# Optimization experiments

Measured on AMD Instinct MI355X. Metric: run time of the kernel, lower is better.

Reference implementation:

```python
"""Two layers of a bidirectional hybrid encoder trunk, applied with the same weights to two request groups.

Inputs:
  x_prompt (BATCH, SEQ, D_MODEL), x_sample (DEC_BATCH, DEC_SEQ, D_MODEL): residual streams
  c_prompt (BATCH, D_MODEL), c_sample (DEC_BATCH, D_MODEL): per-sequence conditioning vectors
Outputs:
  (y_prompt (BATCH, SEQ, D_MODEL), y_sample (DEC_BATCH, DEC_SEQ, D_MODEL))

Layer pattern: even layers = [2-D neighbourhood attention | multi-scale pooling] as parallel head groups,
odd layers = [windowed GQA with sink | short gated conv] as parallel head groups; each followed by a SwiGLU FFN.
All sub-layers: RMSNorm pre-norm, adaLN shift/scale/gate from c, plain residual add. Final RMSNorm.
"""
import jax, jax.numpy as jnp
from jax import lax

D_MODEL = 1024
BATCH = 4
SEQ = 4096
DEPTH = 2
DEC_BATCH = 2
DEC_SEQ = 16384

HEAD_DIM = 64
MIX_WIDTH = D_MODEL
NA_HEADS = (MIX_WIDTH // 2) // HEAD_DIM
NA_WIDTH = NA_HEADS * HEAD_DIM
GRID_W = 64
NA_WIN_ROWS = 8
NA_WIN_COLS = 16
POOL_WIDTH = MIX_WIDTH - NA_WIDTH
POOL_WINDOWS = (2, 4, 8, 16)
POOL_GROUPS = len(POOL_WINDOWS)
POOL_GROUP_DIM = POOL_WIDTH // POOL_GROUPS
EVEN_IN = 3 * NA_WIDTH + POOL_WIDTH
SWA_HEADS = 8
SWA_KV_HEADS = 2
SWA_WIDTH = SWA_HEADS * HEAD_DIM
SWA_KV_WIDTH = SWA_KV_HEADS * HEAD_DIM
SWA_WINDOW = 128
SWA_BLOCK = 128
CONV_WIDTH = MIX_WIDTH - SWA_WIDTH
CONV_K = 3
ODD_IN = SWA_WIDTH + 2 * SWA_KV_WIDTH + 3 * CONV_WIDTH
D_FF = -(-(8 * D_MODEL) // (3 * 256)) * 256
ROPE_THETA = 10000.0
EPS = 1e-6
N_EVEN = (DEPTH + 1) // 2
N_ODD = DEPTH // 2


def _rmsnorm(x, g):
    xf = x.astype(jnp.float32)
    y = xf * lax.rsqrt(jnp.mean(xf * xf, axis=-1, keepdims=True) + EPS)
    return (y * g.astype(jnp.float32)).astype(x.dtype)


def _modulate(h, shift, scale):
    return h * (1 + scale[:, None, :]) + shift[:, None, :]


def _rope(x):
    L = x.shape[1]
    inv = 1.0 / (ROPE_THETA ** (jnp.arange(0, HEAD_DIM, 2, dtype=jnp.float32) / HEAD_DIM))
    ang = jnp.arange(L, dtype=jnp.float32)[:, None] * inv[None, :]
    cos = jnp.cos(ang)[None, :, None, :]
    sin = jnp.sin(ang)[None, :, None, :]
    x1, x2 = jnp.split(x.astype(jnp.float32), 2, axis=-1)
    out = jnp.concatenate([x1 * cos - x2 * sin, x1 * sin + x2 * cos], axis=-1)
    return out.astype(x.dtype)


def _neighbourhood_attention(q, k, v, rpb):
    B, L, H, Dh = q.shape
    rows = L // GRID_W
    wr = min(NA_WIN_ROWS, rows)
    r = jnp.arange(rows)
    row_start = jnp.clip(r - wr // 2, 0, rows - wr)
    key_rows = row_start[:, None] + jnp.arange(wr)[None, :]
    cq = jnp.arange(GRID_W)
    col_start = jnp.clip(cq - NA_WIN_COLS // 2, 0, GRID_W - NA_WIN_COLS)
    kc = jnp.arange(GRID_W)
    col_ok = (kc[None, :] >= col_start[:, None]) & (kc[None, :] < col_start[:, None] + NA_WIN_COLS)
    qg = q.reshape(B, rows, GRID_W, H, Dh)
    kg = k.reshape(B, rows, GRID_W, H, Dh)[:, key_rows]
    vg = v.reshape(B, rows, GRID_W, H, Dh)[:, key_rows]
    s = jnp.einsum('brqhd,brikhd->bhrqik', qg, kg).astype(jnp.float32) * (Dh ** -0.5)
    dr = key_rows - r[:, None] + (NA_WIN_ROWS - 1)
    dc = jnp.clip(kc[None, :] - cq[:, None], -(NA_WIN_COLS - 1), NA_WIN_COLS - 1) + (NA_WIN_COLS - 1)
    bias = rpb.astype(jnp.float32)[:, dr][..., dc]
    bias = bias.transpose(0, 1, 3, 2, 4)
    s = jnp.where(col_ok[None, None, None, :, None, :], s + bias[None], -jnp.inf)
    p = jax.nn.softmax(s.reshape(B, H, rows, GRID_W, wr * GRID_W), axis=-1)
    p = p.reshape(B, H, rows, GRID_W, wr, GRID_W).astype(v.dtype)
    out = jnp.einsum('bhrqik,brikhd->brqhd', p, vg)
    return out.reshape(B, L, H * Dh)


def _multiscale_pool(u, w_grp, scale):
    B, L, _ = u.shape
    ug = u.reshape(B, L, POOL_GROUPS, POOL_GROUP_DIM)
    cs = jnp.cumsum(ug.astype(jnp.float32), axis=1)
    cs = jnp.pad(cs, ((0, 0), (1, 0), (0, 0), (0, 0)))
    t = jnp.arange(L)
    pooled = []
    for g, w in enumerate(POOL_WINDOWS):
        lo = jnp.clip(t - w // 2, 0, L)
        hi = jnp.clip(t - w // 2 + w, 0, L)
        csg = cs[:, :, g]
        cnt = (hi - lo).astype(jnp.float32)[None, :, None]
        pooled.append((csg[:, hi] - csg[:, lo]) / cnt)
    mixed = jnp.stack(pooled, axis=2) - ug.astype(jnp.float32)
    y = jnp.einsum('blgc,gce->blge', mixed.astype(u.dtype), w_grp)
    return y.reshape(B, L, POOL_WIDTH) * scale


def _window_gqa_sink(q, k, v, sink):
    B, L, Hq, Dh = q.shape
    Hkv = k.shape[2]
    G = Hq // Hkv
    nb = L // SWA_BLOCK
    qb = q.reshape(B, nb, SWA_BLOCK, Hkv, G, Dh)
    pad = ((0, 0), (SWA_BLOCK, SWA_BLOCK), (0, 0), (0, 0))
    kp = jnp.pad(k, pad)
    vp = jnp.pad(v, pad)
    idx = jnp.arange(nb)[:, None] * SWA_BLOCK + jnp.arange(3 * SWA_BLOCK)[None, :]
    kb = kp[:, idx]
    vb = vp[:, idx]
    s = jnp.einsum('bnqhgd,bnkhd->bhgnqk', qb, kb).astype(jnp.float32) * (Dh ** -0.5)
    qpos = jnp.arange(nb)[:, None] * SWA_BLOCK + jnp.arange(SWA_BLOCK)[None, :]
    kpos = idx - SWA_BLOCK
    ok = (jnp.abs(qpos[:, :, None] - kpos[:, None, :]) <= SWA_WINDOW) & (kpos >= 0)[:, None, :] & (kpos < L)[:, None, :]
    s = jnp.where(ok[None, None, None], s, -jnp.inf)
    sink_l = sink.astype(jnp.float32).reshape(Hkv, G)[None, :, :, None, None, None]
    m = jnp.maximum(jnp.max(s, axis=-1, keepdims=True), sink_l)
    e = jnp.exp(s - m)
    p = e / (jnp.sum(e, axis=-1, keepdims=True) + jnp.exp(sink_l - m))
    out = jnp.einsum('bhgnqk,bnkhd->bnqhgd', p.astype(v.dtype), vb)
    return out.reshape(B, L, Hq * Dh)


def _gated_short_conv(bg, cg, xin, w, b):
    u = cg * xin
    L = u.shape[1]
    up = jnp.pad(u, ((0, 0), (CONV_K // 2, CONV_K // 2), (0, 0)))
    conv = b
    for j in range(CONV_K):
        conv = conv + up[:, j:j + L] * w[j]
    return bg * conv


def _even_mixer(h, w_in, rpb, pool_w, pool_scale, w_out):
    B, L, _ = h.shape
    z = h @ w_in
    q, k, v, u = jnp.split(z, [NA_WIDTH, 2 * NA_WIDTH, 3 * NA_WIDTH], axis=-1)
    shp = (B, L, NA_HEADS, HEAD_DIM)
    a = _neighbourhood_attention(q.reshape(shp), k.reshape(shp), v.reshape(shp), rpb)
    p = _multiscale_pool(u, pool_w, pool_scale)
    return jnp.concatenate([a, p], axis=-1) @ w_out


def _odd_mixer(h, w_in, sink, conv_w, conv_b, w_out):
    B, L, _ = h.shape
    z = h @ w_in
    s1 = SWA_WIDTH
    s2 = s1 + SWA_KV_WIDTH
    s3 = s2 + SWA_KV_WIDTH
    s4 = s3 + CONV_WIDTH
    s5 = s4 + CONV_WIDTH
    q, k, v, bg, cg, xin = jnp.split(z, [s1, s2, s3, s4, s5], axis=-1)
    q = _rope(q.reshape(B, L, SWA_HEADS, HEAD_DIM))
    k = _rope(k.reshape(B, L, SWA_KV_HEADS, HEAD_DIM))
    v = v.reshape(B, L, SWA_KV_HEADS, HEAD_DIM)
    a = _window_gqa_sink(q, k, v, sink)
    d = _gated_short_conv(bg, cg, xin, conv_w, conv_b)
    return jnp.concatenate([a, d], axis=-1) @ w_out


def _swiglu(h, w1, w3, w2):
    return (jax.nn.silu(h @ w1) * (h @ w3)) @ w2


def _trunk(x, c, ada_w, ada_b, norm_g, final_g, ffn_w1, ffn_w3, ffn_w2,
           even_w_in, na_rpb, pool_w, pool_scale, even_w_out,
           odd_w_in, swa_sink, conv_w, conv_b, odd_w_out):
    c_act = jax.nn.silu(c)
    for i in range(DEPTH):
        mod = c_act @ ada_w[i] + ada_b[i]
        sh1, sc1, g1, sh2, sc2, g2 = jnp.split(mod, 6, axis=-1)
        h = _modulate(_rmsnorm(x, norm_g[i, 0]), sh1, sc1)
        j = i // 2
        if i % 2 == 0:
            mix = _even_mixer(h, even_w_in[j], na_rpb[j], pool_w[j], pool_scale[j], even_w_out[j])
        else:
            mix = _odd_mixer(h, odd_w_in[j], swa_sink[j], conv_w[j], conv_b[j], odd_w_out[j])
        x = x + g1[:, None, :] * mix
        h = _modulate(_rmsnorm(x, norm_g[i, 1]), sh2, sc2)
        x = x + g2[:, None, :] * _swiglu(h, ffn_w1[i], ffn_w3[i], ffn_w2[i])
    return _rmsnorm(x, final_g)


def setup_inputs(seed: int = 0) -> dict:
    key = jax.random.key(seed)
    ks = jax.random.split(key, 24)
    f32 = jnp.float32
    n = lambda k, s: jax.random.normal(k, s, dtype=f32)
    D = D_MODEL
    return {
        "x_prompt": n(ks[0], (BATCH, SEQ, D)),
        "x_sample": n(ks[1], (DEC_BATCH, DEC_SEQ, D)),
        "c_prompt": n(ks[2], (BATCH, D)),
        "c_sample": n(ks[3], (DEC_BATCH, D)),
        "ada_w": n(ks[4], (DEPTH, D, 6 * D)) * (0.5 * D ** -0.5),
        "ada_b": n(ks[5], (DEPTH, 6 * D)) * 0.01,
        "norm_g": 1.0 + 0.01 * n(ks[6], (DEPTH, 2, D)),
        "final_g": 1.0 + 0.01 * n(ks[7], (D,)),
        "ffn_w1": n(ks[8], (DEPTH, D, D_FF)) * D ** -0.5,
        "ffn_w3": n(ks[9], (DEPTH, D, D_FF)) * D ** -0.5,
        "ffn_w2": n(ks[10], (DEPTH, D_FF, D)) * D_FF ** -0.5,
        "even_w_in": n(ks[11], (N_EVEN, D, EVEN_IN)) * D ** -0.5,
        "na_rpb": n(ks[12], (N_EVEN, NA_HEADS, 2 * NA_WIN_ROWS - 1, 2 * NA_WIN_COLS - 1)) * 0.1,
        "pool_w": n(ks[13], (N_EVEN, POOL_GROUPS, POOL_GROUP_DIM, POOL_GROUP_DIM)) * POOL_GROUP_DIM ** -0.5,
        "pool_scale": 1.0 + 0.02 * n(ks[14], (N_EVEN, POOL_WIDTH)),
        "even_w_out": n(ks[15], (N_EVEN, MIX_WIDTH, D)) * MIX_WIDTH ** -0.5,
        "odd_w_in": n(ks[16], (N_ODD, D, ODD_IN)) * D ** -0.5,
        "swa_sink": n(ks[17], (N_ODD, SWA_HEADS)) * 0.5,
        "conv_w": n(ks[18], (N_ODD, CONV_K, CONV_WIDTH)) * CONV_K ** -0.5,
        "conv_b": n(ks[19], (N_ODD, CONV_WIDTH)) * 0.01,
        "odd_w_out": n(ks[20], (N_ODD, MIX_WIDTH, D)) * MIX_WIDTH ** -0.5,
    }


def reference(x_prompt, x_sample, c_prompt, c_sample, ada_w, ada_b, norm_g, final_g,
              ffn_w1, ffn_w3, ffn_w2, even_w_in, na_rpb, pool_w, pool_scale, even_w_out,
              odd_w_in, swa_sink, conv_w, conv_b, odd_w_out):
    y_prompt = _trunk(x_prompt, c_prompt, ada_w, ada_b, norm_g, final_g, ffn_w1, ffn_w3, ffn_w2,
                      even_w_in, na_rpb, pool_w, pool_scale, even_w_out,
                      odd_w_in, swa_sink, conv_w, conv_b, odd_w_out)
    y_sample = _trunk(x_sample, c_sample, ada_w, ada_b, norm_g, final_g, ffn_w1, ffn_w3, ffn_w2,
                      even_w_in, na_rpb, pool_w, pool_scale, even_w_out,
                      odd_w_in, swa_sink, conv_w, conv_b, odd_w_out)
    return (y_prompt, y_sample)
```

## Files before the change

### kernel.hip

```cpp
#include <hip/hip_runtime.h>
#include <hip/hip_cooperative_groups.h>
#include <cstdio>
#include <cstdint>
namespace cg = cooperative_groups;
namespace pg8 {
#define PG8_LAS __attribute__((address_space(3)))
typedef unsigned short bf16_t;
typedef short bf16x8 __attribute__((ext_vector_type(8)));
typedef float f32x4 __attribute__((ext_vector_type(4)));
typedef unsigned u32x4 __attribute__((ext_vector_type(4)));
constexpr int BM = 256, BK = 64, HALF = 128, HTB = HALF * BK * 2  , STAGE_BYTES = 8 * HTB, NXCD = 8, WGM = 8;

__host__ __device__ __forceinline__ int lds_byte(int r, int c) { const int st = (r >> 4) * 2 + (c >> 5), rr = r & 15, cc = c & 31, ob = rr * 64 + cc * 2; return st * 1024 + (ob ^ (((ob >> 9) & 1) << 5)); }
__host__ __device__ __forceinline__ void stage_rc(int b, int& R, int& C) { const int st = b / 1024, sb = b % 1024, swz = sb ^ (((sb >> 9) & 1) << 5); R = (st >> 1) * 16 + swz / 64; C = (st & 1) * 32 + (swz % 64) / 2; }
__host__ __device__ __forceinline__ int perm32(int rho) { const int n = rho >> 4, i = rho & 15; return 8 * (i >> 2) + 4 * n + (i & 3); }

struct Unit { int pm, pn; };
struct Gemm { const bf16_t* A; const bf16_t* Bt; int M, N, K; };

struct StaticOrder {
    int nM, nN, nwg, G, c;
    __host__ __device__ void init(int M, int N, int G_, int c_) { nM = M / BM; nN = N / BM; nwg = nM * nN; G = G_; c = c_; }
    __host__ __device__ bool next(int i, Unit& u) const {
        const long L = (long)i * G + c; if (L >= nwg) return false;
        int wgid = (int)L; { const int q = nwg / NXCD, r = nwg % NXCD, xcd = wgid % NXCD, off = wgid / NXCD; wgid = (xcd < r ? xcd * (q + 1) : r * (q + 1) + (xcd - r) * q) + off; }
        const int nig = WGM * nN, gid = wgid / nig, fm = gid * WGM, gsz = (nM - fm) < WGM ? (nM - fm) : WGM;
        u.pm = fm + ((wgid % nig) % gsz); u.pn = (wgid % nig) / gsz; return true;
    }
    __device__ __forceinline__ void a_ready(const Unit&) const {}
    __device__ __forceinline__ void done(const Unit&) const {}
};

typedef float f32x2_t __attribute__((ext_vector_type(2))); typedef __bf16 bf16x2_t __attribute__((ext_vector_type(2)));
__device__ __forceinline__ unsigned cvt_pk_bf16(float lo, float hi) { f32x2_t v = {lo, hi}; bf16x2_t b = __builtin_convertvector(v, bf16x2_t); return __builtin_bit_cast(unsigned, b); }

__device__ __forceinline__ int epi_batch(int rbase) { return rbase < 16384 ? (rbase >> 12) : 4 + ((rbase - 16384) >> 14); }
struct EpiBf16R {
    static constexpr bool PERM = true, AFTER_DRAIN = false;
    bf16_t* O; int ldc; int rope_cols; const float* cosT; const float* sinT; const float* ssq; const float* sw; int swld;
    __device__ __forceinline__ void operator()(const f32x4 (&acc)[2][2][4][2], const Unit& u, int wr, int wc, int fr, int fq) const {
        const int row0 = u.pm * BM + wr * 64 + fr; const int col0 = u.pn * BM + wc * 32 + 8 * fq;
        const float* swp = sw + (size_t)epi_batch(u.pm * BM) * swld + col0;
        f32x4 swv[2][2];
#pragma unroll
        for (int bj = 0; bj < 2; ++bj) { swv[bj][0] = *(const f32x4*)(swp + bj * HALF); swv[bj][1] = *(const f32x4*)(swp + bj * HALF + 4); }
#pragma unroll
        for (int ai = 0; ai < 2; ++ai)
#pragma unroll
            for (int m = 0; m < 4; ++m) { const int row = row0 + ai * HALF + m * 16; bf16_t* rowp = O + (size_t)row * ldc + col0; const int pos = row & (row < 16384 ? 4095 : 16383);
                const float rstd = __builtin_amdgcn_rsqf(ssq[row] * (1.0f / 1024.0f) + 1e-6f);
#pragma unroll
                for (int bj = 0; bj < 2; ++bj) { f32x4 v0 = acc[ai][bj][m][0] * rstd + swv[bj][0], v1 = acc[ai][bj][m][1] * rstd + swv[bj][1];
                    const int c = col0 + bj * HALF;
                    if (c < rope_cols) { const int i0 = (c & 63) >> 1; const f32x4 cs = *(const f32x4*)(cosT + (size_t)pos * 32 + i0), sn = *(const f32x4*)(sinT + (size_t)pos * 32 + i0);
                        f32x4 w0, w1;
                        w0[0] = v0[0] * cs[0] - v0[1] * sn[0]; w0[1] = v0[0] * sn[0] + v0[1] * cs[0];
                        w0[2] = v0[2] * cs[1] - v0[3] * sn[1]; w0[3] = v0[2] * sn[1] + v0[3] * cs[1];
                        w1[0] = v1[0] * cs[2] - v1[1] * sn[2]; w1[1] = v1[0] * sn[2] + v1[1] * cs[2];
                        w1[2] = v1[2] * cs[3] - v1[3] * sn[3]; w1[3] = v1[2] * sn[3] + v1[3] * cs[3];
                        v0 = w0; v1 = w1; }
                    u32x4 w; w.x = cvt_pk_bf16(v0[0], v0[1]); w.y = cvt_pk_bf16(v0[2], v0[3]); w.z = cvt_pk_bf16(v1[0], v1[1]); w.w = cvt_pk_bf16(v1[2], v1[3]);
                    *(u32x4*)(rowp + bj * HALF) = w; } }
    }
};
__device__ __forceinline__ float silu_f(float x) { return x * __builtin_amdgcn_rcpf(1.0f + __builtin_amdgcn_exp2f(-1.4426950408889634f * x)); }
struct EpiSwiGLU {
    static constexpr bool PERM = true, AFTER_DRAIN = false;
    bf16_t* O; int ldc; const float* ssq; const float* sw;
    __device__ __forceinline__ void operator()(const f32x4 (&acc)[2][2][4][2], const Unit& u, int wr, int wc, int fr, int fq) const {
        const int row0 = u.pm * BM + wr * 64 + fr; const int col0 = u.pn * HALF + wc * 32 + 8 * fq;
        const float* swp = sw + (size_t)epi_batch(u.pm * BM) * 5632 + u.pn * BM + wc * 32 + 8 * fq;
        const f32x4 sg0 = *(const f32x4*)(swp), sg1 = *(const f32x4*)(swp + 4), su0 = *(const f32x4*)(swp + HALF), su1 = *(const f32x4*)(swp + HALF + 4);
#pragma unroll
        for (int ai = 0; ai < 2; ++ai)
#pragma unroll
            for (int m = 0; m < 4; ++m) { const int row = row0 + ai * HALF + m * 16; bf16_t* rowp = O + (size_t)row * ldc + col0;
                const float rstd = __builtin_amdgcn_rsqf(ssq[row] * (1.0f / 1024.0f) + 1e-6f);
                const f32x4 g0 = acc[ai][0][m][0] * rstd + sg0, g1 = acc[ai][0][m][1] * rstd + sg1, u0 = acc[ai][1][m][0] * rstd + su0, u1 = acc[ai][1][m][1] * rstd + su1;
                u32x4 w; w.x = cvt_pk_bf16(silu_f(g0[0]) * u0[0], silu_f(g0[1]) * u0[1]); w.y = cvt_pk_bf16(silu_f(g0[2]) * u0[2], silu_f(g0[3]) * u0[3]);
                w.z = cvt_pk_bf16(silu_f(g1[0]) * u1[0], silu_f(g1[1]) * u1[1]); w.w = cvt_pk_bf16(silu_f(g1[2]) * u1[2], silu_f(g1[3]) * u1[3]);
                *(u32x4*)rowp = w; }
    }
};
template <bool FUSE> struct EpiRes {
    static constexpr bool PERM = false, AFTER_DRAIN = false;
    const float* srcA; const float* srcB; float* out; const float* gate;
    float* ssqn; const float* gpn; bf16_t* xg;
    __device__ __forceinline__ void operator()(const f32x4 (&acc)[2][2][4][2], const Unit& u, int wr, int wc, int fr, int fq) const {
        const int rbase = u.pm * BM; const int row0 = rbase + wr * 64 + fr, col0 = u.pn * BM + wc * 32 + 4 * fq;
        const int b = epi_batch(rbase);
        const float* src = rbase < 16384 ? srcA : srcB - (size_t)16384 * 1024;
        const float* g = gate + (size_t)b * 6144 + col0;
        f32x4 gv[2][2], gpv[2][2];
#pragma unroll
        for (int bj = 0; bj < 2; ++bj)
#pragma unroll
            for (int n = 0; n < 2; ++n) { gv[bj][n] = *(const f32x4*)(g + bj * HALF + n * 16); if (FUSE) gpv[bj][n] = *(const f32x4*)(gpn + (size_t)b * 1024 + col0 + bj * HALF + n * 16); }
#pragma unroll
        for (int ai = 0; ai < 2; ++ai)
#pragma unroll
            for (int m = 0; m < 4; ++m) { const int row = row0 + ai * HALF + m * 16; const size_t off = (size_t)row * 1024 + col0; float s2 = 0.f;
#pragma unroll
                for (int bj = 0; bj < 2; ++bj)
#pragma unroll
                    for (int n = 0; n < 2; ++n) { const f32x4 s = *(const f32x4*)(src + off + bj * HALF + n * 16); const f32x4 o = s + gv[bj][n] * acc[ai][bj][m][n]; *(f32x4*)(out + off + bj * HALF + n * 16) = o;
                        if (FUSE) { s2 += (o[0] * o[0] + o[1] * o[1]) + (o[2] * o[2] + o[3] * o[3]); const f32x4 y = o * gpv[bj][n];
                            unsigned long long w = (unsigned long long)cvt_pk_bf16(y[0], y[1]) | ((unsigned long long)cvt_pk_bf16(y[2], y[3]) << 32); *(unsigned long long*)(xg + off + bj * HALF + n * 16) = w; } }
                if (FUSE) { s2 += __shfl_xor(s2, 16); s2 += __shfl_xor(s2, 32); if (fq == 0) __hip_atomic_fetch_add(ssqn + row, s2, __ATOMIC_RELAXED, __HIP_MEMORY_SCOPE_AGENT); } }
    }
};

template <class Epi, class Sched, bool ALIGN_EPI = false, bool SP2 = false>
__device__ __forceinline__ void gemm_phase(PG8_LAS unsigned char* lds, const Gemm g, const Sched& S, const Epi& E) {
    int tid_ = threadIdx.x; asm volatile("" : "+v"(tid_));
    const int tid = tid_, wid = __builtin_amdgcn_readfirstlane(tid >> 6), lane = tid & 63, wr = wid >> 2, wc = wid & 3, fr = lane & 15, fq = lane >> 4;
    const int K = g.K, nt = K / BK;
    unsigned voffA[2], voffB[2];
#pragma unroll
    for (int i = 0; i < 2; ++i) { int R, C; stage_rc(tid * 16 + i * 8192, R, C); const int Rb = Epi::PERM ? ((R & ~31) + perm32(R & 31)) : R;
        voffA[i] = (unsigned)(R * K + C) * 2u; voffB[i] = (unsigned)(Rb * K + C) * 2u; }
    const size_t kstep = (size_t)(BK * 2);
    const size_t hstep = (size_t)HALF * K * 2;
    const size_t tstep = 2 * hstep;
    const unsigned ldsw = (unsigned)wid * 1024u;
    const int aoff = lds_byte(wr * 64 + fr, fq * 8), boff = lds_byte(wc * 32 + fr, fq * 8);
#define PG8_SA(b, h) (((b) * 2 + (h)) * HTB)
#define PG8_SB(b, h) ((4 + (b) * 2 + (h)) * HTB)
#define PG8_STAGE(bufoff, gbase, voff) do { _Pragma("unroll") for (int _i = 0; _i < 2; ++_i) \
        __builtin_amdgcn_global_load_lds((const unsigned*)((const char*)(gbase) + (voff)[_i]), (PG8_LAS unsigned*)(lds + (bufoff) + ldsw + _i * 8192), 16, 0, 0); } while (0)
#define PG8_LDA(dst, b, h) do { _Pragma("unroll") for (int m = 0; m < 4; ++m) _Pragma("unroll") for (int k = 0; k < 2; ++k) dst[m][k] = *(const PG8_LAS bf16x8*)(lds + PG8_SA(b, h) + aoff + m * 2048 + k * 1024); } while (0)
#define PG8_LDB(dst, b, h) do { _Pragma("unroll") for (int n = 0; n < 2; ++n) _Pragma("unroll") for (int k = 0; k < 2; ++k) dst[n][k] = *(const PG8_LAS bf16x8*)(lds + PG8_SB(b, h) + boff + n * 2048 + k * 1024); } while (0)
#define PG8_MMA(ai, bj, At, Bt) do { __builtin_amdgcn_s_setprio(1); _Pragma("unroll") for (int m = 0; m < 4; ++m) _Pragma("unroll") for (int n = 0; n < 2; ++n) _Pragma("unroll") for (int k = 0; k < 2; ++k) \
        acc[ai][bj][m][n] = __builtin_amdgcn_mfma_f32_16x16x32_bf16(Bt[n][k], At[m][k], acc[ai][bj][m][n], 0, 0, 0); __builtin_amdgcn_s_setprio(0); } while (0)
#define PG8_WAIT_V(n) asm volatile("s_waitcnt vmcnt(" #n ")" ::: "memory")
#define PG8_WAIT_L(n) asm volatile("s_waitcnt lgkmcnt(" #n ")" ::: "memory")
#define PG8_BAR __builtin_amdgcn_s_barrier()
#define PG8_SCHED __builtin_amdgcn_sched_barrier(0)
    Unit cur, nxt; int ui = 0;
    if (!S.next(0, cur)) return;
    f32x4 acc[2][2][4][2];
#pragma unroll
    for (int a = 0; a < 2; ++a)
#pragma unroll
        for (int b = 0; b < 2; ++b)
#pragma unroll
            for (int m = 0; m < 4; ++m)
#pragma unroll
                for (int n = 0; n < 2; ++n) acc[a][b][m][n] = (f32x4){0.f, 0.f, 0.f, 0.f};
    bf16x8 At[4][2], B0[2][2], B1[2][2];
    const char* cA = (const char*)g.A + (size_t)cur.pm * tstep; const char* cB = (const char*)g.Bt + (size_t)cur.pn * tstep;
    S.a_ready(cur);
    if constexpr (SP2) {
        PG8_STAGE(PG8_SB(0, 0), cB, voffB); PG8_STAGE(PG8_SB(0, 1), cB + hstep, voffB); PG8_STAGE(PG8_SA(0, 0), cA, voffA); PG8_STAGE(PG8_SA(0, 1), cA + hstep, voffA);
        if (wr == 1) PG8_BAR;
        PG8_WAIT_V(2); PG8_BAR;
        PG8_STAGE(PG8_SB(1, 0), cB + kstep, voffB); PG8_STAGE(PG8_SA(1, 0), cA + kstep, voffA); PG8_STAGE(PG8_SB(1, 1), cB + hstep + kstep, voffB);
        PG8_WAIT_V(6); PG8_BAR;
    } else {
        PG8_STAGE(PG8_SB(0, 0), cB, voffB); PG8_STAGE(PG8_SA(0, 0), cA, voffA); PG8_STAGE(PG8_SB(0, 1), cB + hstep, voffB); PG8_STAGE(PG8_SA(0, 1), cA + hstep, voffA);
        if (wr == 1) PG8_BAR;
        PG8_WAIT_V(4); PG8_BAR;
        PG8_STAGE(PG8_SB(1, 0), cB + kstep, voffB); PG8_STAGE(PG8_SA(1, 0), cA + kstep, voffA); PG8_STAGE(PG8_SB(1, 1), cB + hstep + kstep, voffB);
        PG8_WAIT_V(6); PG8_BAR;
    }
    for (;;) {
        const bool has_next = S.next(ui + 1, nxt);
        const char* nA = has_next ? (const char*)g.A + (size_t)nxt.pm * tstep : cA; const char* nB = has_next ? (const char*)g.Bt + (size_t)nxt.pn * tstep : cB;
        for (int t = 0; t < nt; t += 2) {
            const bool last = (t == nt - 2);
            const char* a1 = cA + (size_t)(t + 1) * kstep;
            const char* a2 = last ? nA : cA + (size_t)(t + 2) * kstep; const char* b2 = last ? nB : cB + (size_t)(t + 2) * kstep;
            const char* a3 = a2 + kstep; const char* b3 = b2 + kstep;
            if (last && has_next) S.a_ready(nxt);
            if constexpr (SP2) {
            PG8_LDB(B0, 0, 0); PG8_LDB(B1, 0, 1); PG8_SCHED; PG8_LDA(At, 0, 0); PG8_STAGE(PG8_SA(1, 1), a1 + hstep, voffA);
            PG8_WAIT_V(8); PG8_WAIT_L(0); PG8_BAR; PG8_MMA(0, 0, At, B0); PG8_MMA(0, 1, At, B1); PG8_BAR; PG8_SCHED;
            PG8_LDA(At, 0, 1); PG8_STAGE(PG8_SB(0, 0), b2, voffB); PG8_STAGE(PG8_SB(0, 1), b2 + hstep, voffB); PG8_STAGE(PG8_SA(0, 0), a2, voffA);
            PG8_WAIT_V(8); PG8_WAIT_L(0); PG8_BAR; PG8_MMA(1, 0, At, B0); PG8_MMA(1, 1, At, B1); PG8_BAR; PG8_SCHED;
            PG8_LDB(B0, 1, 0); PG8_LDB(B1, 1, 1); PG8_SCHED; PG8_LDA(At, 1, 0); PG8_STAGE(PG8_SA(0, 1), a2 + hstep, voffA);
            PG8_WAIT_V(8); PG8_WAIT_L(0); PG8_BAR; PG8_MMA(0, 0, At, B0); PG8_MMA(0, 1, At, B1); PG8_BAR; PG8_SCHED;
            PG8_LDA(At, 1, 1); PG8_STAGE(PG8_SB(1, 0), b3, voffB); PG8_STAGE(PG8_SB(1, 1), b3 + hstep, voffB); PG8_STAGE(PG8_SA(1, 0), a3, voffA);
            PG8_WAIT_V(8); PG8_WAIT_L(0); PG8_BAR; PG8_MMA(1, 0, At, B0); PG8_MMA(1, 1, At, B1); PG8_BAR; PG8_SCHED;
            } else {
            PG8_LDB(B0, 0, 0); PG8_SCHED; PG8_LDA(At, 0, 0); PG8_STAGE(PG8_SA(1, 1), a1 + hstep, voffA);
            PG8_WAIT_L(8); PG8_BAR; PG8_WAIT_L(0); PG8_MMA(0, 0, At, B0); PG8_BAR; PG8_SCHED;
            PG8_LDB(B1, 0, 1); PG8_STAGE(PG8_SB(0, 0), b2, voffB);
            PG8_BAR; PG8_WAIT_L(0); PG8_MMA(0, 1, At, B1); PG8_BAR;
            PG8_LDA(At, 0, 1); PG8_STAGE(PG8_SA(0, 0), a2, voffA);
            PG8_BAR; PG8_WAIT_L(0); PG8_MMA(1, 0, At, B0); PG8_BAR; PG8_SCHED;
            PG8_STAGE(PG8_SB(0, 1), b2 + hstep, voffB);
            PG8_WAIT_V(6); PG8_BAR; PG8_MMA(1, 1, At, B1); PG8_BAR;
            PG8_LDB(B0, 1, 0); PG8_SCHED; PG8_LDA(At, 1, 0); PG8_STAGE(PG8_SA(0, 1), a2 + hstep, voffA);
            PG8_WAIT_L(8); PG8_BAR; PG8_WAIT_L(0); PG8_MMA(0, 0, At, B0); PG8_BAR; PG8_SCHED;
            PG8_LDB(B1, 1, 1); PG8_STAGE(PG8_SB(1, 0), b3, voffB);
            PG8_BAR; PG8_WAIT_L(0); PG8_MMA(0, 1, At, B1); PG8_BAR;
            PG8_LDA(At, 1, 1); PG8_STAGE(PG8_SA(1, 0), a3, voffA);
            PG8_BAR; PG8_WAIT_L(0); PG8_MMA(1, 0, At, B0); PG8_BAR; PG8_SCHED;
            PG8_STAGE(PG8_SB(1, 1), b3 + hstep, voffB);
            PG8_WAIT_V(6); PG8_BAR; PG8_MMA(1, 1, At, B1); PG8_BAR;
            }
        }
        if constexpr (ALIGN_EPI) { if (wr == 0) PG8_BAR; }
        if constexpr (!Epi::AFTER_DRAIN) { E(acc, cur, wr, wc, fr, fq); S.done(cur); }
        if (!has_next) break;
#pragma unroll
        for (int a = 0; a < 2; ++a)
#pragma unroll
            for (int b = 0; b < 2; ++b)
#pragma unroll
                for (int m = 0; m < 4; ++m)
#pragma unroll
                    for (int n = 0; n < 2; ++n) acc[a][b][m][n] = (f32x4){0.f, 0.f, 0.f, 0.f};
        cur = nxt; cA = nA; cB = nB; ++ui;
        if constexpr (ALIGN_EPI) { if (wr == 1) PG8_BAR; }
    }
    PG8_WAIT_V(0);
    if constexpr (!ALIGN_EPI) { if (wr == 0) PG8_BAR; }
    PG8_BAR;
    if constexpr (Epi::AFTER_DRAIN) { E.fused(acc, cur, wr, wc, fr, fq, lds, wid, lane); S.done(cur); }
#undef PG8_SA
#undef PG8_SB
#undef PG8_STAGE
#undef PG8_LDA
#undef PG8_LDB
#undef PG8_MMA
#undef PG8_WAIT_V
#undef PG8_WAIT_L
#undef PG8_BAR
#undef PG8_SCHED
}
}

constexpr int D = 1024, TP = 16384, TS = 32768, T = TP + TS, LP = 4096, LS = 16384, NB = 6, DFF = 2816;
constexpr int EVEN_IN = 2048, ODD_IN = 2304;
constexpr float EPS = 1e-6f, LOG2E = 1.4426950408889634f;
constexpr int NWAVES = 8;
constexpr size_t MiB = 1u << 20;
constexpr size_t WS_MOD = 0;
constexpr size_t WS_CTL = 512 * 1024;
constexpr size_t WS_COS = 1 * MiB, WS_SIN = 3 * MiB;
constexpr size_t WS_WINE = 6 * MiB;
constexpr size_t WS_WOE = 10 * MiB;
constexpr size_t WS_WINO = 12 * MiB;
constexpr size_t WS_WOO = 17 * MiB;
constexpr size_t WS_W13 = 19 * MiB;
constexpr size_t WS_W2 = 41 * MiB;
constexpr size_t WS_PW = 52 * MiB;
constexpr size_t WS_HA = 54 * MiB;
constexpr size_t WS_ZR = 150 * MiB;
constexpr size_t WS_H2 = 414 * MiB;
constexpr size_t WS_END = 510 * MiB;
constexpr size_t WS_GP = 640 * 1024;
constexpr size_t WS_SWIN = 5 * MiB;
constexpr size_t WS_SWUP = 5 * MiB + 128 * 1024;
constexpr size_t WS_S = 53 * MiB;
constexpr int LDS_BYTES = 147456;

#define LAS __attribute__((address_space(3)))
typedef unsigned short bf16;
typedef unsigned v4u __attribute__((ext_vector_type(4)));
typedef unsigned v2u __attribute__((ext_vector_type(2)));
typedef float f32x4 __attribute__((ext_vector_type(4)));
typedef float f32x16 __attribute__((ext_vector_type(16)));
typedef short bf16x8 __attribute__((ext_vector_type(8)));
typedef short s16x4 __attribute__((ext_vector_type(4)));
#define LDS_WAIT() asm volatile("s_waitcnt lgkmcnt(0)" ::: "memory")
__device__ __forceinline__ unsigned f2bf(float f) { unsigned u = __builtin_bit_cast(unsigned, f); return (u + 0x7fffu + ((u >> 16) & 1u)) >> 16; }
__device__ __forceinline__ unsigned pk2(float lo, float hi) { return f2bf(lo) | (f2bf(hi) << 16); }
__device__ __forceinline__ float bflo(unsigned w) { return __builtin_bit_cast(float, w << 16); }
__device__ __forceinline__ float bfhi(unsigned w) { return __builtin_bit_cast(float, w & 0xffff0000u); }
__device__ __forceinline__ float wave_sum(float v) {
#pragma unroll
    for (int o = 1; o < 64; o <<= 1) v += __shfl_xor(v, o);
    return v;
}
__device__ __forceinline__ int crow(int r, int hi) { return (r & 3) + 8 * (r >> 2) + 4 * hi; }

struct Args {
    const float *x_p, *x_s, *c_p, *c_s, *ada_w, *ada_b, *norm_g, *final_g, *w1, *w3, *w2, *even_w_in, *rpb, *pool_w, *pool_scale, *even_w_out,
                *odd_w_in, *sink, *conv_w, *conv_b, *odd_w_out;
    float* out; unsigned char* ws;
};

template <class RowMap>
__device__ __forceinline__ void p0_transpose_item(const float* W, int K, int N, bf16* WT, LAS float* scr, int item, int lane, RowMap rowmap) {
    const int nblk = N / 32, kb = item / nblk, nb = item % nblk, k0 = 64 * kb, n0 = 32 * nb;
#pragma unroll 8
    for (int i = 0; i < 32; ++i) { const int kk = 2 * i + (lane >> 5); scr[kk * 33 + (lane & 31)] = W[(size_t)(k0 + kk) * N + n0 + (lane & 31)]; }
    LDS_WAIT(); asm volatile("" ::: "memory");
    const int c = lane & 7;
#pragma unroll
    for (int j = 0; j < 4; ++j) { const int n = (lane >> 3) + 8 * j; const LAS float* s = scr + (8 * c) * 33 + n;
        v4u o; o.x = pk2(s[0 * 33], s[1 * 33]); o.y = pk2(s[2 * 33], s[3 * 33]); o.z = pk2(s[4 * 33], s[5 * 33]); o.w = pk2(s[6 * 33], s[7 * 33]);
        *(v4u*)(WT + (size_t)rowmap(n0 + n) * K + k0 + 8 * c) = o; }
    LDS_WAIT(); asm volatile("" ::: "memory");
}
struct MapId { __device__ __forceinline__ int operator()(int n) const { return n; } };
struct MapRope { __device__ __forceinline__ int operator()(int n) const { if (n >= 640) return n; const int d = n & 63; return (n & ~63) + ((d & 31) << 1) + (d >> 5); } };
struct MapW1 { __device__ __forceinline__ int operator()(int n) const { return ((n >> 7) << 8) + (n & 127); } };
struct MapW3 { __device__ __forceinline__ int operator()(int n) const { return ((n >> 7) << 8) + 128 + (n & 127); } };

__device__ __forceinline__ int batch_of(int row) { return row < TP ? (row >> 12) : 4 + ((row - TP) >> 14); }

__device__ __forceinline__ void norm_row(const float* xrow, const float* gam, const float* sc, bf16* orow, float* sq, int lane) {
    const f32x4* xr = (const f32x4*)xrow + lane;
    f32x4 v[4]; float s = 0.f;
#pragma unroll
    for (int j = 0; j < 4; ++j) { v[j] = xr[64 * j]; s += (v[j].x * v[j].x + v[j].y * v[j].y) + (v[j].z * v[j].z + v[j].w * v[j].w); }
    s = wave_sum(s); if (lane == 0) *sq = s;
    unsigned long long* o8 = (unsigned long long*)orow + lane;
#pragma unroll
    for (int j = 0; j < 4; ++j) { const f32x4 g = ((const f32x4*)gam)[lane + 64 * j], a = ((const f32x4*)sc)[lane + 64 * j];
        const f32x4 y = v[j] * g * (a + 1.0f);
        o8[64 * j] = (unsigned long long)pk2(y.x, y.y) | ((unsigned long long)pk2(y.z, y.w) << 32); }
}
__device__ __forceinline__ void p1_phase(const Args& A, LAS unsigned char* lds, int tid, int lane, int wave, int G) {
    const float* mod = (const float*)(A.ws + WS_MOD);
    float* GP = (float*)(A.ws + WS_GP);
    for (int i = blockIdx.x * NWAVES * 64 + tid; i < 4 * NB * D; i += G * NWAVES * 64) { const int sidx = i / (NB * D), b = (i / D) % NB, k = i & 1023; const int l = sidx >> 1, wh = sidx & 1;
        GP[i] = A.norm_g[sidx * D + k] * (1.0f + mod[((size_t)l * NB + b) * 6144 + wh * 3072 + 1024 + k]); }
    LAS float* shv = (LAS float*)lds;
    LAS float* part = (LAS float*)(lds + 24576);
    float* SWin = (float*)(A.ws + WS_SWIN); float* SWup = (float*)(A.ws + WS_SWUP);
    for (int cb = blockIdx.x; cb < 244; cb += G) {
        const float* W; int N, n0, l, wh, kind; int r = cb;
        if (r < 32) { kind = 0; l = 0; wh = 0; W = A.even_w_in; N = EVEN_IN; n0 = r * 64; }
        else if (r < 68) { r -= 32; kind = 1; l = 1; wh = 0; W = A.odd_w_in; N = ODD_IN; n0 = r * 64; }
        else { r -= 68; const int q = r / 44; l = q >> 1; kind = 2 + (q & 1); wh = 1; W = (kind == 2 ? A.w1 : A.w3) + (size_t)l * D * DFF; N = DFF; n0 = (r % 44) * 64; }
        __syncthreads();
        for (int i = tid; i < NB * D; i += NWAVES * 64) { const int b = i >> 10, k = i & 1023; shv[i] = mod[((size_t)l * NB + b) * 6144 + wh * 3072 + k]; }
        __syncthreads();
        const int n = n0 + lane; const float* w = W + n; float acc[NB] = {0.f, 0.f, 0.f, 0.f, 0.f, 0.f}; const int k0 = wave * 128;
#pragma unroll 16
        for (int k = 0; k < 128; ++k) { const float wv = w[(size_t)(k0 + k) * N];
#pragma unroll
            for (int b = 0; b < NB; ++b) acc[b] += shv[b * D + k0 + k] * wv; }
#pragma unroll
        for (int b = 0; b < NB; ++b) part[(wave * NB + b) * 64 + lane] = acc[b];
        __syncthreads();
        if (wave < NB) { float sm = 0.f;
#pragma unroll
            for (int w8 = 0; w8 < NWAVES; ++w8) sm += part[(w8 * NB + wave) * 64 + lane];
            const int nn = kind == 1 ? MapRope()(n) : (kind == 2 ? MapW1()(n) : (kind == 3 ? MapW3()(n) : n));
            float* dst = kind < 2 ? SWin + ((size_t)l * NB + wave) * ODD_IN : SWup + ((size_t)l * NB + wave) * 5632; dst[nn] = sm; }
    }
    __syncthreads();
    const int gw = blockIdx.x * NWAVES + wave, NGW = G * NWAVES;
    bf16* H = (bf16*)(A.ws + WS_HA); float* S0 = (float*)(A.ws + WS_S);
    for (int m = gw; m < T; m += NGW) {
        const int b = batch_of(m); const float* xrow = m < TP ? A.x_p + (size_t)m * D : A.x_s + (size_t)(m - TP) * D;
        norm_row(xrow, A.norm_g, mod + (size_t)b * 6144 + 1024, H + (size_t)m * D, S0 + m, lane);
    }
}

#define MFMA32(a, b, c) __builtin_amdgcn_mfma_f32_32x32x16_bf16((a), (b), (c), 0, 0, 0)
struct KVFrag { bf16x8 kf[4]; v4u vld[4]; };
__device__ __forceinline__ void flash_load(KVFrag& f, const bf16* Kp, const bf16* Vp, int ldz, int lane) {
    const int r32 = lane & 31, hi = lane >> 5;
#pragma unroll
    for (int ds = 0; ds < 4; ++ds) f.kf[ds] = *(const bf16x8*)(Kp + (size_t)r32 * ldz + 16 * ds + 8 * hi);
#pragma unroll
    for (int i = 0; i < 4; ++i) f.vld[i] = *(const v4u*)(Vp + (size_t)((lane >> 3) + 8 * i) * ldz + (lane & 7) * 8);
    asm volatile("" ::: "memory");
}
template <class SF>
__device__ __forceinline__ void flash_compute(const KVFrag& f, LAS unsigned char* vt, const bf16x8 (&qf)[4], float& m, float& l, f32x16 (&o)[2], int lane, const SF& sf) {
    const int hi = lane >> 5;
    f32x16 p = {};
#pragma unroll
    for (int ds = 0; ds < 4; ++ds) p = MFMA32(f.kf[ds], qf[ds], p);
#pragma unroll
    for (int i = 0; i < 4; ++i) *(LAS v4u*)(vt + ((lane >> 3) + 8 * i) * 128 + (lane & 7) * 16) = f.vld[i];
    float mx = -INFINITY;
#pragma unroll
    for (int r = 0; r < 16; ++r) { p[r] = sf(p[r], r); mx = fmaxf(mx, p[r]); }
    mx = fmaxf(mx, __shfl_xor(mx, 32));
    const float mnew = fmaxf(m, mx);
    if (__builtin_amdgcn_ballot_w64(mnew > m) != 0ull) {
        const float alpha = __builtin_amdgcn_exp2f(m - mnew); l *= alpha;
#pragma unroll
        for (int r = 0; r < 16; ++r) { o[0][r] *= alpha; o[1][r] *= alpha; }
        m = mnew;
    }
    float rs = 0.f;
#pragma unroll
    for (int r = 0; r < 16; ++r) { p[r] = __builtin_amdgcn_exp2f(p[r] - m); rs += p[r]; }
    l += rs;
    bf16x8 pb[2];
#pragma unroll
    for (int s = 0; s < 2; ++s) { v4u w; w.x = pg8::cvt_pk_bf16(p[8 * s], p[8 * s + 1]); w.y = pg8::cvt_pk_bf16(p[8 * s + 2], p[8 * s + 3]); w.z = pg8::cvt_pk_bf16(p[8 * s + 4], p[8 * s + 5]); w.w = pg8::cvt_pk_bf16(p[8 * s + 6], p[8 * s + 7]); pb[s] = __builtin_bit_cast(bf16x8, w); }
    LDS_WAIT();
    const int i16 = lane & 15, q4 = i16 >> 2, p4 = i16 & 3, blk = (lane >> 4) & 1;
#pragma unroll
    for (int dh = 0; dh < 2; ++dh)
#pragma unroll
        for (int s = 0; s < 2; ++s) {
            const LAS unsigned char* a0 = vt + (16 * s + 4 * hi + q4) * 128 + (32 * dh + 16 * blk) * 2 + 8 * p4;
            const s16x4 lo = __builtin_bit_cast(s16x4, __builtin_amdgcn_ds_read_tr16_b64_v4i16((LAS s16x4*)a0));
            const s16x4 hh = __builtin_bit_cast(s16x4, __builtin_amdgcn_ds_read_tr16_b64_v4i16((LAS s16x4*)(a0 + 8 * 128)));
            const bf16x8 vf = __builtin_shufflevector(lo, hh, 0, 1, 2, 3, 4, 5, 6, 7);
            o[dh] = MFMA32(vf, pb[s], o[dh]);
        }
    LDS_WAIT();
}
__device__ __forceinline__ void flash_store(bf16* orow, const f32x16 (&o)[2], float l, int lane) {
    const int hi = lane >> 5; const float inv = 1.0f / (l + __shfl_xor(l, 32));
#pragma unroll
    for (int dh = 0; dh < 2; ++dh)
#pragma unroll
        for (int g = 0; g < 4; ++g) { v2u w; w.x = pk2(o[dh][4 * g] * inv, o[dh][4 * g + 1] * inv); w.y = pk2(o[dh][4 * g + 2] * inv, o[dh][4 * g + 3] * inv);
            *(v2u*)(orow + 32 * dh + 8 * g + 4 * hi) = w; }
}

__device__ __forceinline__ void p0_phase(const Args& A, LAS unsigned char* lds, int tid, int lane, int wave, int G) {
    float* mod = (float*)(A.ws + WS_MOD);
    {
        LAS float* cact = (LAS float*)lds;
        LAS float* part = (LAS float*)(lds + 24576);
        for (int i = tid; i < NB * D; i += NWAVES * 64) { const int b = i >> 10, k = i & 1023; const float c = b < 4 ? A.c_p[b * D + k] : A.c_s[(b - 4) * D + k]; cact[i] = c / (1.0f + __expf(-c)); }
        __syncthreads();
        for (int cb = blockIdx.x; cb < 2 * 6144 / 64; cb += G) {
            const int layer = cb / 96, j = (cb % 96) * 64 + lane; const float* w = A.ada_w + (size_t)layer * D * 6144 + j;
            float acc[NB] = {0.f, 0.f, 0.f, 0.f, 0.f, 0.f};
            const int k0 = wave * 128;
#pragma unroll 16
            for (int k = 0; k < 128; ++k) { const float wv = w[(size_t)(k0 + k) * 6144];
#pragma unroll
                for (int b = 0; b < NB; ++b) acc[b] += cact[b * D + k0 + k] * wv; }
#pragma unroll
            for (int b = 0; b < NB; ++b) part[(wave * NB + b) * 64 + lane] = acc[b];
            __syncthreads();
            if (wave < NB) { float s = A.ada_b[layer * 6144 + j];
#pragma unroll
                for (int w8 = 0; w8 < NWAVES; ++w8) s += part[(w8 * NB + wave) * 64 + lane];
                mod[((size_t)layer * NB + wave) * 6144 + j] = s; }
            __syncthreads();
        }
    }
    const int gw = blockIdx.x * NWAVES + wave, NGW = G * NWAVES;
    { float* S = (float*)(A.ws + WS_S) + T; for (int i = blockIdx.x * NWAVES * 64 + tid; i < 3 * T; i += G * NWAVES * 64) S[i] = 0.f; }
    {
        float* cosT = (float*)(A.ws + WS_COS); float* sinT = (float*)(A.ws + WS_SIN);
        for (int i = blockIdx.x * NWAVES * 64 + tid; i < 16384 * 32; i += G * NWAVES * 64) {
            const int pos = i >> 5, k = i & 31; const float inv = 1.0f / powf(10000.0f, (float)(2 * k) / 64.0f); const float ang = (float)pos * inv;
            double s, c; sincos((double)ang, &s, &c); cosT[i] = (float)c; sinT[i] = (float)s; }
    }
    {
        LAS float* scr = (LAS float*)(lds + 65536 + wave * 8704);
        constexpr int I_WINE = 16 * 64, I_WO = 16 * 32, I_WINO = 16 * 72, I_W1 = 16 * 88, I_W2 = 44 * 32, I_PW = 2 * 4;
        constexpr int NITEMS = I_WINE + 2 * I_WO + I_WINO + 4 * I_W1 + 2 * I_W2 + 4 * I_PW;
        bf16* ws16 = (bf16*)A.ws;
        for (int it = gw; it < NITEMS; it += NGW) {
            int r = it;
            if (r < I_WINE) { p0_transpose_item(A.even_w_in, D, EVEN_IN, (bf16*)(A.ws + WS_WINE), scr, r, lane, MapId()); continue; } r -= I_WINE;
            if (r < I_WO) { p0_transpose_item(A.even_w_out, D, D, (bf16*)(A.ws + WS_WOE), scr, r, lane, MapId()); continue; } r -= I_WO;
            if (r < I_WO) { p0_transpose_item(A.odd_w_out, D, D, (bf16*)(A.ws + WS_WOO), scr, r, lane, MapId()); continue; } r -= I_WO;
            if (r < I_WINO) { p0_transpose_item(A.odd_w_in, D, ODD_IN, (bf16*)(A.ws + WS_WINO), scr, r, lane, MapRope()); continue; } r -= I_WINO;
            if (r < 2 * I_W1) { const int l = r / I_W1; p0_transpose_item(A.w1 + (size_t)l * D * DFF, D, DFF, (bf16*)(A.ws + WS_W13) + (size_t)l * 5632 * D, scr, r % I_W1, lane, MapW1()); continue; } r -= 2 * I_W1;
            if (r < 2 * I_W1) { const int l = r / I_W1; p0_transpose_item(A.w3 + (size_t)l * D * DFF, D, DFF, (bf16*)(A.ws + WS_W13) + (size_t)l * 5632 * D, scr, r % I_W1, lane, MapW3()); continue; } r -= 2 * I_W1;
            if (r < 2 * I_W2) { const int l = r / I_W2; p0_transpose_item(A.w2 + (size_t)l * DFF * D, DFF, D, (bf16*)(A.ws + WS_W2) + (size_t)l * D * DFF, scr, r % I_W2, lane, MapId()); continue; } r -= 2 * I_W2;
            { const int g = r / I_PW; p0_transpose_item(A.pool_w + (size_t)g * 128 * 128, 128, 128, (bf16*)(A.ws + WS_PW) + (size_t)g * 128 * 128, scr, r % I_PW, lane, MapId()); }
        }
        (void)ws16;
    }
}

struct SfNA { const LAS float* rp; bool rowok; int cq, cs, kc0, hi;
    __device__ __forceinline__ float operator()(float p, int r) const { const int kc = kc0 + crow(r, hi); const bool ok = rowok && (kc >= cs) && (kc < cs + 16); int dc = kc - cq + 15; dc = dc < 0 ? 0 : (dc > 30 ? 30 : dc);
        return ok ? p * (0.125f * LOG2E) + rp[dc] : -INFINITY; } };
__device__ __forceinline__ void even_mixer_phase(const Args& A, LAS unsigned char* lds, int tid, int lane, int wave, int G) {
    const bf16* Z = (const bf16*)(A.ws + WS_ZR); bf16* AO = (bf16*)(A.ws + WS_HA);
    LAS float* rpb = (LAS float*)lds;
    for (int i = tid; i < 8 * 15 * 31; i += NWAVES * 64) rpb[i] = A.rpb[i] * LOG2E;
    __syncthreads();
    LAS unsigned char* vt = lds + 16384 + wave * 4096;
    const int gw = blockIdx.x * NWAVES + wave, NGW = G * NWAVES; const int r32 = lane & 31, hi = lane >> 5;
    constexpr int NTT = T / 32;
#pragma unroll 1
    for (int it = gw; it < NTT * 8; it += NGW) {
        const int hh = it / NTT, tt = it % NTT;
        int sb, rows, rem; if (tt < 512) { sb = (tt >> 7) * LP; rows = 64; rem = tt & 127; } else { const int t2 = tt - 512; sb = TP + (t2 >> 9) * LS; rows = 256; rem = t2 & 511; }
        const int r0 = (rem >> 2) * 2, c0 = (rem & 3) * 16;
        const int rq = r0 + (r32 >> 4), cq = c0 + (r32 & 15); int cs = cq - 8; cs = cs < 0 ? 0 : (cs > 48 ? 48 : cs);
        int rsq = rq - 4; rsq = rsq < 0 ? 0 : (rsq > rows - 8 ? rows - 8 : rsq);
        int rs0 = r0 - 4; rs0 = rs0 < 0 ? 0 : (rs0 > rows - 8 ? rows - 8 : rs0); int rs1 = r0 - 3; rs1 = rs1 < 0 ? 0 : (rs1 > rows - 8 ? rows - 8 : rs1);
        const int nkr = rs1 + 8 - rs0;
        int kc0 = c0 - 8; kc0 = kc0 < 0 ? 0 : (kc0 > 32 ? 32 : kc0);
        const size_t qtok = (size_t)sb + rq * 64 + cq;
        bf16x8 qf[4];
#pragma unroll
        for (int ds = 0; ds < 4; ++ds) qf[ds] = *(const bf16x8*)(Z + qtok * EVEN_IN + hh * 64 + 16 * ds + 8 * hi);
        float m = -1e30f, l = 0.f; f32x16 o[2]; o[0] = f32x16{}; o[1] = f32x16{};
        const bf16* kbase = Z + ((size_t)sb + rs0 * 64 + kc0) * EVEN_IN + 512 + hh * 64;
        KVFrag fa, fb;
        flash_load(fa, kbase, kbase + 512, EVEN_IN, lane);
#pragma unroll 1
        for (int i = 0; i < nkr; i += 2) {
            if (i + 1 < nkr) flash_load(fb, kbase + (size_t)(i + 1) * 64 * EVEN_IN, kbase + (size_t)(i + 1) * 64 * EVEN_IN + 512, EVEN_IN, lane);
            { const int kr = rs0 + i; const bool ok = kr >= rsq && kr < rsq + 8; int dr = kr - rq + 7; dr = dr < 0 ? 0 : (dr > 14 ? 14 : dr);
              SfNA sf{rpb + (hh * 15 + dr) * 31, ok, cq, cs, kc0, hi}; flash_compute(fa, vt, qf, m, l, o, lane, sf); }
            if (i + 1 < nkr) {
                if (i + 2 < nkr) flash_load(fa, kbase + (size_t)(i + 2) * 64 * EVEN_IN, kbase + (size_t)(i + 2) * 64 * EVEN_IN + 512, EVEN_IN, lane);
                const int kr = rs0 + i + 1; const bool ok = kr >= rsq && kr < rsq + 8; int dr = kr - rq + 7; dr = dr < 0 ? 0 : (dr > 14 ? 14 : dr);
                SfNA sf{rpb + (hh * 15 + dr) * 31, ok, cq, cs, kc0, hi}; flash_compute(fb, vt, qf, m, l, o, lane, sf); }
        }
        flash_store(AO + qtok * D + hh * 64, o, l, lane);
    }
    const bf16* PW = (const bf16*)(A.ws + WS_PW);
#pragma unroll 1
    for (int it = gw; it < NTT * 4; it += NGW) {
        const int g = it / NTT, tt = it % NTT, t0 = tt * 32, w = 2 << g, half = w >> 1;
        const int L = t0 < TP ? LP : LS, pos0 = t0 & (L - 1), sb = t0 - pos0, pos = pos0 + r32;
        const int lo = pos - half < 0 ? 0 : pos - half, hiw = pos + half > L ? L : pos + half; const float rc = 1.0f / (float)(hiw - lo);
        const bf16* ub = Z + 1536 + g * 128 + 8 * hi;
        float sm[8][8];
#pragma unroll
        for (int ks = 0; ks < 8; ++ks)
#pragma unroll
            for (int e = 0; e < 8; ++e) sm[ks][e] = 0.f;
#pragma unroll 2
        for (int j = 0; j < w; ++j) { int tp = pos - half + j; const float wt = (tp >= 0 && tp < L) ? 1.0f : 0.0f; tp = tp < 0 ? 0 : (tp >= L ? L - 1 : tp);
            const bf16* up = ub + (size_t)(sb + tp) * EVEN_IN;
            v4u v[8];
#pragma unroll
            for (int ks = 0; ks < 8; ++ks) v[ks] = *(const v4u*)(up + 16 * ks);
#pragma unroll
            for (int ks = 0; ks < 8; ++ks) { sm[ks][0] += wt * bflo(v[ks].x); sm[ks][1] += wt * bfhi(v[ks].x); sm[ks][2] += wt * bflo(v[ks].y); sm[ks][3] += wt * bfhi(v[ks].y);
                sm[ks][4] += wt * bflo(v[ks].z); sm[ks][5] += wt * bfhi(v[ks].z); sm[ks][6] += wt * bflo(v[ks].w); sm[ks][7] += wt * bfhi(v[ks].w); } }
        bf16x8 bfr[8];
        { const bf16* up = ub + (size_t)(sb + pos) * EVEN_IN;
#pragma unroll
          for (int ks = 0; ks < 8; ++ks) { const v4u u = *(const v4u*)(up + 16 * ks);
            v4u mx; mx.x = pg8::cvt_pk_bf16(sm[ks][0] * rc - bflo(u.x), sm[ks][1] * rc - bfhi(u.x)); mx.y = pg8::cvt_pk_bf16(sm[ks][2] * rc - bflo(u.y), sm[ks][3] * rc - bfhi(u.y));
            mx.z = pg8::cvt_pk_bf16(sm[ks][4] * rc - bflo(u.z), sm[ks][5] * rc - bfhi(u.z)); mx.w = pg8::cvt_pk_bf16(sm[ks][6] * rc - bflo(u.w), sm[ks][7] * rc - bfhi(u.w));
            bfr[ks] = __builtin_bit_cast(bf16x8, mx); } }
#pragma unroll
        for (int et = 0; et < 4; ++et) { f32x16 acc = {};
#pragma unroll
            for (int ks = 0; ks < 8; ++ks) { const bf16x8 af = *(const bf16x8*)(PW + (size_t)g * 16384 + (size_t)(32 * et + r32) * 128 + 16 * ks + 8 * hi); acc = MFMA32(af, bfr[ks], acc); }
            bf16* orow = AO + (size_t)(t0 + r32) * D + 512 + g * 128 + 32 * et; const float* scl = A.pool_scale + g * 128 + 32 * et;
#pragma unroll
            for (int q = 0; q < 4; ++q) { const f32x4 sv = *(const f32x4*)(scl + 8 * q + 4 * hi); v2u wv; wv.x = pg8::cvt_pk_bf16(acc[4 * q] * sv.x, acc[4 * q + 1] * sv.y); wv.y = pg8::cvt_pk_bf16(acc[4 * q + 2] * sv.z, acc[4 * q + 3] * sv.w);
                *(v2u*)(orow + 8 * q + 4 * hi) = wv; } }
    }
}

struct SfSWA { int mode, qi, hi;
    __device__ __forceinline__ float operator()(float p, int r) const { const int ki = crow(r, hi); const bool ok = mode == 0 || (mode < 0 ? ki >= qi : ki <= qi); return ok ? p * (0.125f * LOG2E) : -INFINITY; } };
__device__ __forceinline__ void odd_mixer_phase(const Args& A, LAS unsigned char* lds, int tid, int lane, int wave, int G) {
    const bf16* Z = (const bf16*)(A.ws + WS_ZR); bf16* AO = (bf16*)(A.ws + WS_HA);
    LAS unsigned char* vt = lds + 16384 + wave * 4096;
    const int gw = blockIdx.x * NWAVES + wave, NGW = G * NWAVES; const int r32 = lane & 31, hi = lane >> 5;
    constexpr int NTT = T / 32;
#pragma unroll 1
    for (int it = gw; it < NTT * 8; it += NGW) {
        const int hq = it / NTT, tt = it % NTT, t0 = tt * 32, kvh = hq >> 2;
        const int L = t0 < TP ? LP : LS, pos0 = t0 & (L - 1), sb = t0 - pos0;
        bf16x8 qf[4];
#pragma unroll
        for (int ds = 0; ds < 4; ++ds) qf[ds] = *(const bf16x8*)(Z + (size_t)(t0 + r32) * ODD_IN + hq * 64 + 16 * ds + 8 * hi);
        float m = A.sink[hq] * LOG2E, l = hi == 0 ? 1.0f : 0.0f; f32x16 o[2]; o[0] = f32x16{}; o[1] = f32x16{};
        int jlo = -(pos0 >> 5); jlo = jlo < -4 ? -4 : jlo; int jhi = (L - 32 - pos0) >> 5; jhi = jhi > 4 ? 4 : jhi;
        const bf16* kbase = Z + ((size_t)sb + pos0) * ODD_IN + 512 + kvh * 64;
        KVFrag fa, fb;
        flash_load(fa, kbase + (ptrdiff_t)jlo * 32 * ODD_IN, kbase + (ptrdiff_t)jlo * 32 * ODD_IN + 128, ODD_IN, lane);
#pragma unroll 1
        for (int jt = jlo; jt <= jhi; jt += 2) {
            if (jt + 1 <= jhi) flash_load(fb, kbase + (ptrdiff_t)(jt + 1) * 32 * ODD_IN, kbase + (ptrdiff_t)(jt + 1) * 32 * ODD_IN + 128, ODD_IN, lane);
            { SfSWA sf{jt == -4 ? -1 : (jt == 4 ? 1 : 0), r32, hi}; flash_compute(fa, vt, qf, m, l, o, lane, sf); }
            if (jt + 1 <= jhi) {
                if (jt + 2 <= jhi) flash_load(fa, kbase + (ptrdiff_t)(jt + 2) * 32 * ODD_IN, kbase + (ptrdiff_t)(jt + 2) * 32 * ODD_IN + 128, ODD_IN, lane);
                SfSWA sf{jt + 1 == 4 ? 1 : 0, r32, hi}; flash_compute(fb, vt, qf, m, l, o, lane, sf); }
        }
        flash_store(AO + (size_t)(t0 + r32) * D + hq * 64, o, l, lane);
    }
    for (size_t i = (size_t)blockIdx.x * NWAVES * 64 + tid; i < (size_t)T * 64; i += (size_t)G * NWAVES * 64) {
        const int t = (int)(i >> 6), c = (int)(i & 63) * 8; const int L = t < TP ? LP : LS, pos = t & (L - 1);
        const bf16* zr = Z + (size_t)t * ODD_IN; const v4u bg = *(const v4u*)(zr + 768 + c);
        float cv[8]; { const f32x4 b0 = *(const f32x4*)(A.conv_b + c), b1 = *(const f32x4*)(A.conv_b + c + 4); cv[0] = b0.x; cv[1] = b0.y; cv[2] = b0.z; cv[3] = b0.w; cv[4] = b1.x; cv[5] = b1.y; cv[6] = b1.z; cv[7] = b1.w; }
#pragma unroll
        for (int j = 0; j < 3; ++j) { const int tp = pos + j - 1; if (tp < 0 || tp >= L) continue;
            const bf16* zp = zr + (ptrdiff_t)(j - 1) * ODD_IN; const v4u cgv = *(const v4u*)(zp + 1280 + c), xv = *(const v4u*)(zp + 1792 + c);
            const f32x4 w0 = *(const f32x4*)(A.conv_w + j * 512 + c), w1 = *(const f32x4*)(A.conv_w + j * 512 + c + 4);
            cv[0] += w0.x * (bflo(cgv.x) * bflo(xv.x)); cv[1] += w0.y * (bfhi(cgv.x) * bfhi(xv.x)); cv[2] += w0.z * (bflo(cgv.y) * bflo(xv.y)); cv[3] += w0.w * (bfhi(cgv.y) * bfhi(xv.y));
            cv[4] += w1.x * (bflo(cgv.z) * bflo(xv.z)); cv[5] += w1.y * (bfhi(cgv.z) * bfhi(xv.z)); cv[6] += w1.z * (bflo(cgv.w) * bflo(xv.w)); cv[7] += w1.w * (bfhi(cgv.w) * bfhi(xv.w)); }
        v4u o; o.x = pk2(bflo(bg.x) * cv[0], bfhi(bg.x) * cv[1]); o.y = pk2(bflo(bg.y) * cv[2], bfhi(bg.y) * cv[3]); o.z = pk2(bflo(bg.z) * cv[4], bfhi(bg.z) * cv[5]); o.w = pk2(bflo(bg.w) * cv[6], bfhi(bg.w) * cv[7]);
        *(v4u*)(AO + (size_t)t * D + 512 + c) = o;
    }
}

#define XB_TMO      128
#define XB_XCNT(j)  (256  + 64 * (j))
#define XB_XSUB(j)  (1280 + 64 * (j))
#define XB_XGEN(j)  (2304 + 64 * (j))
#define XB_TOP      3328
#define XB_TOPGEN   3392
#define XCD_BAR_WORDS 3456
#define XB_SPIN_CAP (1u << 18)

__device__ __forceinline__ unsigned xb_ld(unsigned* p)              { return __hip_atomic_load(p, __ATOMIC_RELAXED, __HIP_MEMORY_SCOPE_AGENT); }
__device__ __forceinline__ unsigned xb_add(unsigned* p, unsigned v) { return __hip_atomic_fetch_add(p, v, __ATOMIC_RELAXED, __HIP_MEMORY_SCOPE_AGENT); }
__device__ __forceinline__ unsigned xb_xcc_id() { return (unsigned)__builtin_amdgcn_s_getreg((3 << 11) | 20) & 0xFu; }
#define XB_SPIN(cond, bar) do { unsigned _sp = 0; while (cond) { __builtin_amdgcn_s_sleep(1); \
    if ((++_sp & 255u) == 0u) { if (xb_ld(&(bar)[XB_TMO])) break; if (_sp > XB_SPIN_CAP) { atomicAdd(&(bar)[XB_TMO], 1u); break; } } } } while (0)

struct XcdBarrier {
    unsigned* bar; unsigned x;
    volatile LAS unsigned* st;
};

__device__ __forceinline__ XcdBarrier xcd_barrier_post(unsigned* bar, volatile LAS unsigned* st) {
    XcdBarrier b; b.bar = bar; b.x = xb_xcc_id(); b.st = st;
    if (threadIdx.x == 0) (void)xb_add(&bar[XB_XCNT(b.x)], 1u);
    return b;
}
__device__ __forceinline__ void xcd_barrier_complete(unsigned* bar, unsigned x, unsigned& nloc, unsigned& nx) {
    const unsigned G = gridDim.x * gridDim.y * gridDim.z;
    unsigned sum, cnt, mine, sp = 0u;
    for (;;) {
        sum = 0u; cnt = 0u; mine = 0u;
#pragma unroll
        for (unsigned j = 0; j < 16; ++j) { const unsigned c = xb_ld(&bar[XB_XCNT(j)]); sum += c; cnt += (c > 0u) ? 1u : 0u; mine = (j == x) ? c : mine; }
        if (sum == G) break;
        __builtin_amdgcn_s_sleep(1);
        if ((++sp & 255u) == 0u) { if (xb_ld(&bar[XB_TMO])) break; if (sp > XB_SPIN_CAP) { atomicAdd(&bar[XB_TMO], 1u); break; } }
    }
    nloc = mine > 0u ? mine : 1u; nx = cnt > 0u ? cnt : 1u;
}

__device__ __forceinline__ void xcd_barrier(const XcdBarrier& b) {
    asm volatile("s_waitcnt vmcnt(0)" ::: "memory");
    __syncthreads();
    if (threadIdx.x == 0) {
        unsigned* bar = b.bar;
        __builtin_amdgcn_s_waitcnt(0);
        unsigned nloc = b.st[0], nx = b.st[1];
        if (nloc == 0u) { xcd_barrier_complete(bar, b.x, nloc, nx); b.st[0] = nloc; b.st[1] = nx; }
        const unsigned old = xb_add(&bar[XB_XSUB(b.x)], 1u);
        const unsigned gen = old / nloc;
        if (old + 1u == (gen + 1u) * nloc) {
            __builtin_amdgcn_fence(__ATOMIC_RELEASE, "agent");
            asm volatile("s_waitcnt vmcnt(0)" ::: "memory");
            const unsigned og = xb_add(&bar[XB_TOP], 1u);
            const unsigned tg = og / nx;
            if (og + 1u == (tg + 1u) * nx) xb_add(&bar[XB_TOPGEN], 1u);
            else XB_SPIN(xb_ld(&bar[XB_TOPGEN]) == tg, bar);
            __builtin_amdgcn_fence(__ATOMIC_ACQUIRE, "agent");
            xb_add(&bar[XB_XGEN(b.x)], 1u);
            asm volatile("s_waitcnt vmcnt(0)" ::: "memory");
        } else {
            XB_SPIN(xb_ld(&bar[XB_XGEN(b.x)]) == gen, bar);
            __builtin_amdgcn_fence(__ATOMIC_ACQUIRE, "agent");
            asm volatile("s_waitcnt vmcnt(0)" ::: "memory");
        }
    }
    __syncthreads();
}

__global__ void __launch_bounds__(NWAVES * 64, 2) hybrid_fwd(Args A) {
    extern __shared__ __attribute__((aligned(16))) unsigned char lds_raw[];
    LAS unsigned char* lds = (LAS unsigned char*)lds_raw;
    cg::grid_group grid = cg::this_grid();
    int tid = threadIdx.x, lane = tid & 63, wave = __builtin_amdgcn_readfirstlane(tid >> 6); const int G = gridDim.x;
    int gw = blockIdx.x * NWAVES + wave; const int NGW = G * NWAVES;
    float* const X = A.out; const float* const mod = (const float*)(A.ws + WS_MOD);
    bf16* const HA = (bf16*)(A.ws + WS_HA); bf16* const ZR = (bf16*)(A.ws + WS_ZR);
    const float* cosT = (const float*)(A.ws + WS_COS); const float* sinT = (const float*)(A.ws + WS_SIN);

#define RELAUNDER() do { int t_ = threadIdx.x; asm volatile("" : "+v"(t_)); tid = t_; lane = tid & 63; wave = __builtin_amdgcn_readfirstlane(tid >> 6); gw = blockIdx.x * NWAVES + wave; } while (0)
    p0_phase(A, lds, tid, lane, wave, G);
    { unsigned* bw = (unsigned*)(A.ws + WS_CTL); if (blockIdx.x == 0) for (int i = threadIdx.x; i < XCD_BAR_WORDS; i += NWAVES * 64) __hip_atomic_store(bw + i, 0u, __ATOMIC_RELAXED, __HIP_MEMORY_SCOPE_AGENT); }
    volatile LAS unsigned* bst = (volatile LAS unsigned*)(lds + 143360);
    if (threadIdx.x < 2) bst[threadIdx.x] = 0u;
    grid.sync();
    const XcdBarrier xbar = xcd_barrier_post((unsigned*)(A.ws + WS_CTL), bst);
    RELAUNDER(); p1_phase(A, lds, tid, lane, wave, G);
    xcd_barrier(xbar);
    float* const SS = (float*)(A.ws + WS_S); const float* const GP = (const float*)(A.ws + WS_GP); bf16* const H2 = (bf16*)(A.ws + WS_H2);
#pragma unroll 1
    for (int layer = 0; layer < 2; ++layer) {
        const float* srcA = layer == 0 ? A.x_p : X; const float* srcB = layer == 0 ? A.x_s : X + (size_t)TP * D;
        {
            const int N = layer == 0 ? EVEN_IN : ODD_IN;
            pg8::Gemm g{HA, (const bf16*)(A.ws + (layer == 0 ? WS_WINE : WS_WINO)), T, N, D}; pg8::StaticOrder S; S.init(T, N, G, (int)blockIdx.x);
            pg8::EpiBf16R E{ZR, N, layer == 0 ? 0 : 640, cosT, sinT, SS + (size_t)(layer * 2) * T, (const float*)(A.ws + WS_SWIN) + (size_t)layer * NB * ODD_IN, ODD_IN};
            pg8::gemm_phase<pg8::EpiBf16R, pg8::StaticOrder, true, true>(lds, g, S, E);
        }
        xcd_barrier(xbar);
        RELAUNDER();
        if (layer == 0) even_mixer_phase(A, lds, tid, lane, wave, G); else odd_mixer_phase(A, lds, tid, lane, wave, G);
        xcd_barrier(xbar);
        {
            pg8::Gemm g{HA, (const bf16*)(A.ws + (layer == 0 ? WS_WOE : WS_WOO)), T, D, D}; pg8::StaticOrder S; S.init(T, D, G, (int)blockIdx.x);
            pg8::EpiRes<true> E{srcA, srcB, X, mod + (size_t)layer * NB * 6144 + 2048, SS + (size_t)(layer * 2 + 1) * T, GP + (size_t)(layer * 2 + 1) * NB * D, H2};
            pg8::gemm_phase<pg8::EpiRes<true>, pg8::StaticOrder, true, true>(lds, g, S, E);
        }
        xcd_barrier(xbar);
        {
            pg8::Gemm g{H2, (const bf16*)(A.ws + WS_W13) + (size_t)layer * 5632 * D, T, 5632, D}; pg8::StaticOrder S; S.init(T, 5632, G, (int)blockIdx.x);
            pg8::EpiSwiGLU E{ZR, DFF, SS + (size_t)(layer * 2 + 1) * T, (const float*)(A.ws + WS_SWUP) + (size_t)layer * NB * 5632};
            pg8::gemm_phase<pg8::EpiSwiGLU, pg8::StaticOrder, true, true>(lds, g, S, E);
        }
        xcd_barrier(xbar);
        {
            pg8::Gemm g{ZR, (const bf16*)(A.ws + WS_W2) + (size_t)layer * D * DFF, T, D, DFF}; pg8::StaticOrder S; S.init(T, D, G, (int)blockIdx.x);
            if (layer == 0) { pg8::EpiRes<true> E{X, X + (size_t)TP * D, X, mod + (size_t)layer * NB * 6144 + 5120, SS + (size_t)2 * T, GP + (size_t)2 * NB * D, HA};
                pg8::gemm_phase<pg8::EpiRes<true>, pg8::StaticOrder, true, true>(lds, g, S, E); }
            else { pg8::EpiRes<false> E{X, X + (size_t)TP * D, X, mod + (size_t)layer * NB * 6144 + 5120, nullptr, nullptr, nullptr};
                pg8::gemm_phase<pg8::EpiRes<false>, pg8::StaticOrder, true, true>(lds, g, S, E); }
        }
        xcd_barrier(xbar);
    }
    RELAUNDER();
    for (int mrow = gw; mrow < T; mrow += NGW) {
        f32x4* xr = (f32x4*)(X + (size_t)mrow * D) + lane; f32x4 v[4]; float s = 0.f;
#pragma unroll
        for (int j = 0; j < 4; ++j) { v[j] = xr[64 * j]; s += (v[j].x * v[j].x + v[j].y * v[j].y) + (v[j].z * v[j].z + v[j].w * v[j].w); }
        const float rstd = 1.f / sqrtf(wave_sum(s) * (1.f / D) + EPS);
#pragma unroll
        for (int j = 0; j < 4; ++j) xr[64 * j] = (v[j] * rstd) * ((const f32x4*)A.final_g)[lane + 64 * j];
    }
}

extern "C" void kernel_launch(void* const* d_in, const int* in_sizes, int n_in, void* d_out, int out_size, void* d_ws, size_t ws_size, hipStream_t stream) {
    static int grid = 0;
    if (grid == 0) {
        if (n_in != 21 || out_size != T * D || ws_size < WS_END) { fprintf(stderr, "kernel_launch: unexpected shapes (n_in %d out %d ws %zu)\n", n_in, out_size, ws_size); grid = -1; return; }
        int dev = 0, cus = 0, per_cu = 0;
        hipGetDevice(&dev); hipDeviceGetAttribute(&cus, hipDeviceAttributeMultiprocessorCount, dev);
        hipFuncSetAttribute((const void*)hybrid_fwd, hipFuncAttributeMaxDynamicSharedMemorySize, LDS_BYTES);
        if (hipOccupancyMaxActiveBlocksPerMultiprocessor(&per_cu, (const void*)hybrid_fwd, NWAVES * 64, LDS_BYTES) != hipSuccess || per_cu < 1) per_cu = 1;
        (void)hipGetLastError();
        grid = cus * per_cu;
    }
    if (grid < 0) return;
    Args a{};
    const float** p = (const float**)&a;
    for (int i = 0; i < 21; ++i) p[i] = (const float*)d_in[i];
    a.out = (float*)d_out; a.ws = (unsigned char*)d_ws;
    void* args[] = {&a};
    hipError_t e = hipLaunchCooperativeKernel((const void*)hybrid_fwd, dim3(grid), dim3(NWAVES * 64), args, LDS_BYTES, stream);
    if (e != hipSuccess) fprintf(stderr, "cooperative launch failed: %s (grid %d)\n", hipGetErrorString(e), grid);
}
```

Before: 2.989 ms.

## Cut register pressure, software-pipeline epilogues, and process two query tiles per NA wave

Several changes land at once. Thread and wave IDs are re-derived from a hardware wave slot through an LDS table, and kernel arguments are re-read per phase instead of held live, both to reduce VGPR/SGPR pressure, with launch bounds set for two blocks per CU and the grid pinned to a compile-time constant. The GEMM epilogues prefetch the rstd, rope-table and residual loads one step ahead in double buffers. The neighbourhood-attention loop now handles two query row-pairs per wave, sharing each K/V fragment across two flash softmax states. The risks are heavier reliance on undocumented hardware register reads and a hard failure if the resident grid size differs.

```diff
diff --git a/kernel.hip b/kernel.hip
--- a/kernel.hip
+++ b/kernel.hip
@@ -3,6 +3,14 @@
 #include <cstdio>
 #include <cstdint>
 namespace cg = cooperative_groups;
+#define TID_TAB_OFF (143360 + 64)
+__device__ __forceinline__ int hw_slot() { return (int)(__builtin_amdgcn_s_getreg((5 << 11) | 4) & 63u); }
+__device__ __forceinline__ int my_lane() { unsigned z = 0u; asm volatile("" : "+v"(z)); return (int)__builtin_amdgcn_mbcnt_hi(~0u, __builtin_amdgcn_mbcnt_lo(~0u, z)); }
+__device__ __forceinline__ int my_tid() {
+    extern __shared__ __attribute__((aligned(16))) unsigned char lds_raw[];
+    const volatile __attribute__((address_space(3))) int* tab = (const volatile __attribute__((address_space(3))) int*)((__attribute__((address_space(3))) unsigned char*)lds_raw + TID_TAB_OFF);
+    const int w = __builtin_amdgcn_readfirstlane(tab[hw_slot()]); return w * 64 + my_lane();
+}
 namespace pg8 {
 #define PG8_LAS __attribute__((address_space(3)))
 typedef unsigned short bf16_t;
@@ -41,26 +49,35 @@
     __device__ __forceinline__ void operator()(const f32x4 (&acc)[2][2][4][2], const Unit& u, int wr, int wc, int fr, int fq) const {
         const int row0 = u.pm * BM + wr * 64 + fr; const int col0 = u.pn * BM + wc * 32 + 8 * fq;
         const float* swp = sw + (size_t)epi_batch(u.pm * BM) * swld + col0;
-        f32x4 swv[2][2];
+        f32x4 swv[2][2]; float sq[8];
 #pragma unroll
         for (int bj = 0; bj < 2; ++bj) { swv[bj][0] = *(const f32x4*)(swp + bj * HALF); swv[bj][1] = *(const f32x4*)(swp + bj * HALF + 4); }
 #pragma unroll
-        for (int ai = 0; ai < 2; ++ai)
-#pragma unroll
-            for (int m = 0; m < 4; ++m) { const int row = row0 + ai * HALF + m * 16; bf16_t* rowp = O + (size_t)row * ldc + col0; const int pos = row & (row < 16384 ? 4095 : 16383);
-                const float rstd = __builtin_amdgcn_rsqf(ssq[row] * (1.0f / 1024.0f) + 1e-6f);
-#pragma unroll
-                for (int bj = 0; bj < 2; ++bj) { f32x4 v0 = acc[ai][bj][m][0] * rstd + swv[bj][0], v1 = acc[ai][bj][m][1] * rstd + swv[bj][1];
-                    const int c = col0 + bj * HALF;
-                    if (c < rope_cols) { const int i0 = (c & 63) >> 1; const f32x4 cs = *(const f32x4*)(cosT + (size_t)pos * 32 + i0), sn = *(const f32x4*)(sinT + (size_t)pos * 32 + i0);
-                        f32x4 w0, w1;
-                        w0[0] = v0[0] * cs[0] - v0[1] * sn[0]; w0[1] = v0[0] * sn[0] + v0[1] * cs[0];
-                        w0[2] = v0[2] * cs[1] - v0[3] * sn[1]; w0[3] = v0[2] * sn[1] + v0[3] * cs[1];
-                        w1[0] = v1[0] * cs[2] - v1[1] * sn[2]; w1[1] = v1[0] * sn[2] + v1[1] * cs[2];
-                        w1[2] = v1[2] * cs[3] - v1[3] * sn[3]; w1[3] = v1[2] * sn[3] + v1[3] * cs[3];
-                        v0 = w0; v1 = w1; }
-                    u32x4 w; w.x = cvt_pk_bf16(v0[0], v0[1]); w.y = cvt_pk_bf16(v0[2], v0[3]); w.z = cvt_pk_bf16(v1[0], v1[1]); w.w = cvt_pk_bf16(v1[2], v1[3]);
-                    *(u32x4*)(rowp + bj * HALF) = w; } }
+        for (int rg = 0; rg < 8; ++rg) sq[rg] = ssq[row0 + (rg >> 2) * HALF + (rg & 3) * 16];
+        const bool rope0 = col0 < rope_cols, rope1 = col0 + HALF < rope_cols;
+        const int i0 = (col0 & 63) >> 1;
+        f32x4 tb[2][2];
+#define EPI_TBL(buf, rg) do { const int row_ = row0 + ((rg) >> 2) * HALF + ((rg) & 3) * 16; const size_t po_ = (size_t)(row_ & (row_ < 16384 ? 4095 : 16383)) * 32 + i0; \
+            tb[buf][0] = *(const f32x4*)(cosT + po_); tb[buf][1] = *(const f32x4*)(sinT + po_); } while (0)
+        if (rope0) EPI_TBL(0, 0);
+        asm volatile("" ::: "memory");
+#pragma unroll
+        for (int rg = 0; rg < 8; ++rg) { const int ai = rg >> 2, m = rg & 3; const int row = row0 + ai * HALF + m * 16; bf16_t* rowp = O + (size_t)row * ldc + col0;
+            if (rope0 && rg < 7) { if ((rg & 1) == 0) EPI_TBL(1, rg + 1); else EPI_TBL(0, rg + 1); }
+            asm volatile("" ::: "memory");
+            const float rstd = __builtin_amdgcn_rsqf(sq[rg] * (1.0f / 1024.0f) + 1e-6f);
+#pragma unroll
+            for (int bj = 0; bj < 2; ++bj) { f32x4 v0 = acc[ai][bj][m][0] * rstd + swv[bj][0], v1 = acc[ai][bj][m][1] * rstd + swv[bj][1];
+                if (bj == 0 ? rope0 : rope1) { const f32x4 cs = tb[rg & 1][0], sn = tb[rg & 1][1];
+                    f32x4 w0, w1;
+                    w0[0] = v0[0] * cs[0] - v0[1] * sn[0]; w0[1] = v0[0] * sn[0] + v0[1] * cs[0];
+                    w0[2] = v0[2] * cs[1] - v0[3] * sn[1]; w0[3] = v0[2] * sn[1] + v0[3] * cs[1];
+                    w1[0] = v1[0] * cs[2] - v1[1] * sn[2]; w1[1] = v1[0] * sn[2] + v1[1] * cs[2];
+                    w1[2] = v1[2] * cs[3] - v1[3] * sn[3]; w1[3] = v1[2] * sn[3] + v1[3] * cs[3];
+                    v0 = w0; v1 = w1; }
+                u32x4 w; w.x = cvt_pk_bf16(v0[0], v0[1]); w.y = cvt_pk_bf16(v0[2], v0[3]); w.z = cvt_pk_bf16(v1[0], v1[1]); w.w = cvt_pk_bf16(v1[2], v1[3]);
+                *(u32x4*)(rowp + bj * HALF) = w; } }
+#undef EPI_TBL
     }
 };
 __device__ __forceinline__ float silu_f(float x) { return x * __builtin_amdgcn_rcpf(1.0f + __builtin_amdgcn_exp2f(-1.4426950408889634f * x)); }
@@ -71,11 +88,13 @@
         const int row0 = u.pm * BM + wr * 64 + fr; const int col0 = u.pn * HALF + wc * 32 + 8 * fq;
         const float* swp = sw + (size_t)epi_batch(u.pm * BM) * 5632 + u.pn * BM + wc * 32 + 8 * fq;
         const f32x4 sg0 = *(const f32x4*)(swp), sg1 = *(const f32x4*)(swp + 4), su0 = *(const f32x4*)(swp + HALF), su1 = *(const f32x4*)(swp + HALF + 4);
-#pragma unroll
-        for (int ai = 0; ai < 2; ++ai)
-#pragma unroll
-            for (int m = 0; m < 4; ++m) { const int row = row0 + ai * HALF + m * 16; bf16_t* rowp = O + (size_t)row * ldc + col0;
-                const float rstd = __builtin_amdgcn_rsqf(ssq[row] * (1.0f / 1024.0f) + 1e-6f);
+        float sq[8];
+#pragma unroll
+        for (int rg = 0; rg < 8; ++rg) sq[rg] = ssq[row0 + (rg >> 2) * HALF + (rg & 3) * 16];
+        asm volatile("" ::: "memory");
+#pragma unroll
+        for (int rg = 0; rg < 8; ++rg) { const int ai = rg >> 2, m = rg & 3; const int row = row0 + ai * HALF + m * 16; bf16_t* rowp = O + (size_t)row * ldc + col0;
+                const float rstd = __builtin_amdgcn_rsqf(sq[rg] * (1.0f / 1024.0f) + 1e-6f);
                 const f32x4 g0 = acc[ai][0][m][0] * rstd + sg0, g1 = acc[ai][0][m][1] * rstd + sg1, u0 = acc[ai][1][m][0] * rstd + su0, u1 = acc[ai][1][m][1] * rstd + su1;
                 u32x4 w; w.x = cvt_pk_bf16(silu_f(g0[0]) * u0[0], silu_f(g0[1]) * u0[1]); w.y = cvt_pk_bf16(silu_f(g0[2]) * u0[2], silu_f(g0[3]) * u0[3]);
                 w.z = cvt_pk_bf16(silu_f(g1[0]) * u1[0], silu_f(g1[1]) * u1[1]); w.w = cvt_pk_bf16(silu_f(g1[2]) * u1[2], silu_f(g1[3]) * u1[3]);
@@ -90,29 +109,44 @@
         const int rbase = u.pm * BM; const int row0 = rbase + wr * 64 + fr, col0 = u.pn * BM + wc * 32 + 4 * fq;
         const int b = epi_batch(rbase);
         const float* src = rbase < 16384 ? srcA : srcB - (size_t)16384 * 1024;
-        const float* g = gate + (size_t)b * 6144 + col0;
-        f32x4 gv[2][2], gpv[2][2];
-#pragma unroll
-        for (int bj = 0; bj < 2; ++bj)
-#pragma unroll
-            for (int n = 0; n < 2; ++n) { gv[bj][n] = *(const f32x4*)(g + bj * HALF + n * 16); if (FUSE) gpv[bj][n] = *(const f32x4*)(gpn + (size_t)b * 1024 + col0 + bj * HALF + n * 16); }
-#pragma unroll
-        for (int ai = 0; ai < 2; ++ai)
-#pragma unroll
-            for (int m = 0; m < 4; ++m) { const int row = row0 + ai * HALF + m * 16; const size_t off = (size_t)row * 1024 + col0; float s2 = 0.f;
-#pragma unroll
-                for (int bj = 0; bj < 2; ++bj)
-#pragma unroll
-                    for (int n = 0; n < 2; ++n) { const f32x4 s = *(const f32x4*)(src + off + bj * HALF + n * 16); const f32x4 o = s + gv[bj][n] * acc[ai][bj][m][n]; *(f32x4*)(out + off + bj * HALF + n * 16) = o;
-                        if (FUSE) { s2 += (o[0] * o[0] + o[1] * o[1]) + (o[2] * o[2] + o[3] * o[3]); const f32x4 y = o * gpv[bj][n];
-                            unsigned long long w = (unsigned long long)cvt_pk_bf16(y[0], y[1]) | ((unsigned long long)cvt_pk_bf16(y[2], y[3]) << 32); *(unsigned long long*)(xg + off + bj * HALF + n * 16) = w; } }
-                if (FUSE) { s2 += __shfl_xor(s2, 16); s2 += __shfl_xor(s2, 32); if (fq == 0) __hip_atomic_fetch_add(ssqn + row, s2, __ATOMIC_RELAXED, __HIP_MEMORY_SCOPE_AGENT); } }
+        const float* g = gate + (size_t)b * 6144 + col0; const float* gp = gpn + (size_t)b * 1024 + col0;
+        const unsigned ob0 = (unsigned)(row0 * 1024 + col0) * 4u;
+        const char* srcb = (const char*)src; char* outb = (char*)out; char* xgb = (char*)xg;
+        f32x4 pre[2][8], gv[2], gpv[2]; float s2[4] = {0.f, 0.f, 0.f, 0.f};
+#define EPI_RO(ai, m, co) (ob0 + (unsigned)(((ai) * HALF + (m) * 16) * 1024 + (co)) * 4u)
+#define EPI_LD(buf, k) do { const int ai_ = (k) >> 1, cb_ = ((k) & 1) * HALF; \
+            _Pragma("unroll") for (int n = 0; n < 2; ++n) { gv[n] = *(const f32x4*)(g + cb_ + n * 16); if (FUSE) gpv[n] = *(const f32x4*)(gp + cb_ + n * 16); } \
+            _Pragma("unroll") for (int m = 0; m < 4; ++m) _Pragma("unroll") for (int n = 0; n < 2; ++n) pre[buf][m * 2 + n] = *(const f32x4*)(srcb + EPI_RO(ai_, m, cb_ + n * 16)); } while (0)
+        EPI_LD(0, 0);
+        asm volatile("" ::: "memory");
+#pragma unroll
+        for (int k = 0; k < 4; ++k) { const int ai = k >> 1, bj = k & 1, cb = bj * HALF;
+#pragma unroll
+            for (int m = 0; m < 4; ++m)
+#pragma unroll
+                for (int n = 0; n < 2; ++n) { const f32x4 o = pre[k & 1][m * 2 + n] + gv[n] * acc[ai][bj][m][n]; pre[k & 1][m * 2 + n] = o;
+                    if (FUSE) s2[m] += (o[0] * o[0] + o[1] * o[1]) + (o[2] * o[2] + o[3] * o[3]); }
+            const f32x4 gpc0 = gpv[0], gpc1 = gpv[1];
+            if (k < 3) { if ((k & 1) == 0) EPI_LD(1, k + 1); else EPI_LD(0, k + 1); }
+            asm volatile("" ::: "memory");
+#pragma unroll
+            for (int m = 0; m < 4; ++m)
+#pragma unroll
+                for (int n = 0; n < 2; ++n) { const unsigned ob = EPI_RO(ai, m, cb + n * 16); const f32x4 o = pre[k & 1][m * 2 + n];
+                    *(f32x4*)(outb + ob) = o;
+                    if (FUSE) { const f32x4 y = o * (n == 0 ? gpc0 : gpc1); *(unsigned long long*)(xgb + (ob >> 1)) = (unsigned long long)cvt_pk_bf16(y[0], y[1]) | ((unsigned long long)cvt_pk_bf16(y[2], y[3]) << 32); } }
+            if (FUSE && bj == 1) {
+#pragma unroll
+                for (int m = 0; m < 4; ++m) { float t = s2[m]; s2[m] = 0.f; t += __shfl_xor(t, 16); t += __shfl_xor(t, 32); if (fq == 0) __hip_atomic_fetch_add(ssqn + row0 + ai * HALF + m * 16, t, __ATOMIC_RELAXED, __HIP_MEMORY_SCOPE_AGENT); } }
+        }
+#undef EPI_LD
+#undef EPI_RO
     }
 };
 
 template <class Epi, class Sched, bool ALIGN_EPI = false, bool SP2 = false>
 __device__ __forceinline__ void gemm_phase(PG8_LAS unsigned char* lds, const Gemm g, const Sched& S, const Epi& E) {
-    int tid_ = threadIdx.x; asm volatile("" : "+v"(tid_));
+    int tid_ = my_tid(); asm volatile("" : "+v"(tid_));
     const int tid = tid_, wid = __builtin_amdgcn_readfirstlane(tid >> 6), lane = tid & 63, wr = wid >> 2, wc = wid & 3, fr = lane & 15, fq = lane >> 4;
     const int K = g.K, nt = K / BK;
     unsigned voffA[2], voffB[2];
@@ -234,7 +268,7 @@
 constexpr int D = 1024, TP = 16384, TS = 32768, T = TP + TS, LP = 4096, LS = 16384, NB = 6, DFF = 2816;
 constexpr int EVEN_IN = 2048, ODD_IN = 2304;
 constexpr float EPS = 1e-6f, LOG2E = 1.4426950408889634f;
-constexpr int NWAVES = 8;
+constexpr int NWAVES = 8, GRID = 256;
 constexpr size_t MiB = 1u << 20;
 constexpr size_t WS_MOD = 0;
 constexpr size_t WS_CTL = 512 * 1024;
@@ -403,6 +437,57 @@
         }
     LDS_WAIT();
 }
+struct FState { float m, l; f32x16 o[2]; };
+template <class SF>
+__device__ __forceinline__ bf16x8 flash_softmax(f32x16& p, FState& st, const SF& sf, bf16x8& pb1) {
+    float mx = -INFINITY;
+#pragma unroll
+    for (int r = 0; r < 16; ++r) { p[r] = sf(p[r], r); mx = fmaxf(mx, p[r]); }
+    mx = fmaxf(mx, __shfl_xor(mx, 32));
+    const float mnew = fmaxf(st.m, mx);
+    if (__builtin_amdgcn_ballot_w64(mnew > st.m) != 0ull) {
+        const float alpha = __builtin_amdgcn_exp2f(st.m - mnew); st.l *= alpha;
+#pragma unroll
+        for (int r = 0; r < 16; ++r) { st.o[0][r] *= alpha; st.o[1][r] *= alpha; }
+        st.m = mnew;
+    }
+    float rs = 0.f;
+#pragma unroll
+    for (int r = 0; r < 16; ++r) { p[r] = __builtin_amdgcn_exp2f(p[r] - st.m); rs += p[r]; }
+    st.l += rs;
+    v4u w0, w1;
+    w0.x = pg8::cvt_pk_bf16(p[0], p[1]); w0.y = pg8::cvt_pk_bf16(p[2], p[3]); w0.z = pg8::cvt_pk_bf16(p[4], p[5]); w0.w = pg8::cvt_pk_bf16(p[6], p[7]);
+    w1.x = pg8::cvt_pk_bf16(p[8], p[9]); w1.y = pg8::cvt_pk_bf16(p[10], p[11]); w1.z = pg8::cvt_pk_bf16(p[12], p[13]); w1.w = pg8::cvt_pk_bf16(p[14], p[15]);
+    pb1 = __builtin_bit_cast(bf16x8, w1); return __builtin_bit_cast(bf16x8, w0);
+}
+template <class SFA, class SFB>
+__device__ __forceinline__ void flash_compute2(KVFrag& f, bool has_next, const bf16* nK, const bf16* nV, int ldz, LAS unsigned char* vt, const bf16x8 (&qa)[4], const bf16x8 (&qb)[4],
+                                               FState& sa, FState& sb, int lane, const SFA& sfa, const SFB& sfb) {
+    const int hi = lane >> 5;
+    f32x16 pa = {}, pbv = {};
+#pragma unroll
+    for (int ds = 0; ds < 4; ++ds) { pa = MFMA32(f.kf[ds], qa[ds], pa); pbv = MFMA32(f.kf[ds], qb[ds], pbv); }
+#pragma unroll
+    for (int i = 0; i < 4; ++i) *(LAS v4u*)(vt + ((lane >> 3) + 8 * i) * 128 + (lane & 7) * 16) = f.vld[i];
+    if (has_next) flash_load(f, nK, nV, ldz, lane);
+    bf16x8 a0, a1, b0, b1;
+    a0 = flash_softmax(pa, sa, sfa, a1);
+    b0 = flash_softmax(pbv, sb, sfb, b1);
+    LDS_WAIT();
+    const int i16 = lane & 15, q4 = i16 >> 2, p4 = i16 & 3, blk = (lane >> 4) & 1;
+#pragma unroll
+    for (int dh = 0; dh < 2; ++dh)
+#pragma unroll
+        for (int s = 0; s < 2; ++s) {
+            const LAS unsigned char* a_ = vt + (16 * s + 4 * hi + q4) * 128 + (32 * dh + 16 * blk) * 2 + 8 * p4;
+            const s16x4 lo = __builtin_bit_cast(s16x4, __builtin_amdgcn_ds_read_tr16_b64_v4i16((LAS s16x4*)a_));
+            const s16x4 hh = __builtin_bit_cast(s16x4, __builtin_amdgcn_ds_read_tr16_b64_v4i16((LAS s16x4*)(a_ + 8 * 128)));
+            const bf16x8 vf = __builtin_shufflevector(lo, hh, 0, 1, 2, 3, 4, 5, 6, 7);
+            sa.o[dh] = MFMA32(vf, s == 0 ? a0 : a1, sa.o[dh]);
+            sb.o[dh] = MFMA32(vf, s == 0 ? b0 : b1, sb.o[dh]);
+        }
+    LDS_WAIT();
+}
 __device__ __forceinline__ void flash_store(bf16* orow, const f32x16 (&o)[2], float l, int lane) {
     const int hi = lane >> 5; const float inv = 1.0f / (l + __shfl_xor(l, 32));
 #pragma unroll
@@ -476,35 +561,34 @@
     LAS unsigned char* vt = lds + 16384 + wave * 4096;
     const int gw = blockIdx.x * NWAVES + wave, NGW = G * NWAVES; const int r32 = lane & 31, hi = lane >> 5;
     constexpr int NTT = T / 32;
+    constexpr int NQT = T / 64;
 #pragma unroll 1
-    for (int it = gw; it < NTT * 8; it += NGW) {
-        const int hh = it / NTT, tt = it % NTT;
-        int sb, rows, rem; if (tt < 512) { sb = (tt >> 7) * LP; rows = 64; rem = tt & 127; } else { const int t2 = tt - 512; sb = TP + (t2 >> 9) * LS; rows = 256; rem = t2 & 511; }
-        const int r0 = (rem >> 2) * 2, c0 = (rem & 3) * 16;
-        const int rq = r0 + (r32 >> 4), cq = c0 + (r32 & 15); int cs = cq - 8; cs = cs < 0 ? 0 : (cs > 48 ? 48 : cs);
-        int rsq = rq - 4; rsq = rsq < 0 ? 0 : (rsq > rows - 8 ? rows - 8 : rsq);
-        int rs0 = r0 - 4; rs0 = rs0 < 0 ? 0 : (rs0 > rows - 8 ? rows - 8 : rs0); int rs1 = r0 - 3; rs1 = rs1 < 0 ? 0 : (rs1 > rows - 8 ? rows - 8 : rs1);
-        const int nkr = rs1 + 8 - rs0;
+    for (int it = gw; it < NQT * 8; it += NGW) {
+        const int hh = it / NQT, tt = it % NQT;
+        int sb, rows, rem; if (tt < 256) { sb = (tt >> 6) * LP; rows = 64; rem = tt & 63; } else { const int t2 = tt - 256; sb = TP + (t2 >> 8) * LS; rows = 256; rem = t2 & 255; }
+        const int r0 = (rem >> 2) * 4, c0 = (rem & 3) * 16;
+        const int rqa = r0 + (r32 >> 4), rqb = rqa + 2, cq = c0 + (r32 & 15); int cs = cq - 8; cs = cs < 0 ? 0 : (cs > 48 ? 48 : cs);
+        int rsa = rqa - 4; rsa = rsa < 0 ? 0 : (rsa > rows - 8 ? rows - 8 : rsa); int rsb = rqb - 4; rsb = rsb < 0 ? 0 : (rsb > rows - 8 ? rows - 8 : rsb);
+        int rs0 = r0 - 4; rs0 = rs0 < 0 ? 0 : (rs0 > rows - 8 ? rows - 8 : rs0); int rs3 = r0 - 1; rs3 = rs3 < 0 ? 0 : (rs3 > rows - 8 ? rows - 8 : rs3);
+        const int nkr = rs3 + 8 - rs0;
         int kc0 = c0 - 8; kc0 = kc0 < 0 ? 0 : (kc0 > 32 ? 32 : kc0);
-        const size_t qtok = (size_t)sb + rq * 64 + cq;
-        bf16x8 qf[4];
-#pragma unroll
-        for (int ds = 0; ds < 4; ++ds) qf[ds] = *(const bf16x8*)(Z + qtok * EVEN_IN + hh * 64 + 16 * ds + 8 * hi);
-        float m = -1e30f, l = 0.f; f32x16 o[2]; o[0] = f32x16{}; o[1] = f32x16{};
+        const size_t qta = (size_t)sb + rqa * 64 + cq, qtb = qta + 128;
+        bf16x8 qa[4], qb[4];
+#pragma unroll
+        for (int ds = 0; ds < 4; ++ds) { qa[ds] = *(const bf16x8*)(Z + qta * EVEN_IN + hh * 64 + 16 * ds + 8 * hi); qb[ds] = *(const bf16x8*)(Z + qtb * EVEN_IN + hh * 64 + 16 * ds + 8 * hi); }
+        FState sa, sbs; sa.m = -1e30f; sa.l = 0.f; sa.o[0] = f32x16{}; sa.o[1] = f32x16{}; sbs.m = -1e30f; sbs.l = 0.f; sbs.o[0] = f32x16{}; sbs.o[1] = f32x16{};
         const bf16* kbase = Z + ((size_t)sb + rs0 * 64 + kc0) * EVEN_IN + 512 + hh * 64;
-        KVFrag fa, fb;
-        flash_load(fa, kbase, kbase + 512, EVEN_IN, lane);
+        KVFrag f;
+        flash_load(f, kbase, kbase + 512, EVEN_IN, lane);
 #pragma unroll 1
-        for (int i = 0; i < nkr; i += 2) {
-            if (i + 1 < nkr) flash_load(fb, kbase + (size_t)(i + 1) * 64 * EVEN_IN, kbase + (size_t)(i + 1) * 64 * EVEN_IN + 512, EVEN_IN, lane);
-            { const int kr = rs0 + i; const bool ok = kr >= rsq && kr < rsq + 8; int dr = kr - rq + 7; dr = dr < 0 ? 0 : (dr > 14 ? 14 : dr);
-              SfNA sf{rpb + (hh * 15 + dr) * 31, ok, cq, cs, kc0, hi}; flash_compute(fa, vt, qf, m, l, o, lane, sf); }
-            if (i + 1 < nkr) {
-                if (i + 2 < nkr) flash_load(fa, kbase + (size_t)(i + 2) * 64 * EVEN_IN, kbase + (size_t)(i + 2) * 64 * EVEN_IN + 512, EVEN_IN, lane);
-                const int kr = rs0 + i + 1; const bool ok = kr >= rsq && kr < rsq + 8; int dr = kr - rq + 7; dr = dr < 0 ? 0 : (dr > 14 ? 14 : dr);
-                SfNA sf{rpb + (hh * 15 + dr) * 31, ok, cq, cs, kc0, hi}; flash_compute(fb, vt, qf, m, l, o, lane, sf); }
-        }
-        flash_store(AO + qtok * D + hh * 64, o, l, lane);
+        for (int i = 0; i < nkr; ++i) {
+            const int kr = rs0 + i; const bf16* nk = kbase + (size_t)(i + 1) * 64 * EVEN_IN;
+            int dra = kr - rqa + 7; dra = dra < 0 ? 0 : (dra > 14 ? 14 : dra); int drb = kr - rqb + 7; drb = drb < 0 ? 0 : (drb > 14 ? 14 : drb);
+            SfNA sfa{rpb + (hh * 15 + dra) * 31, kr >= rsa && kr < rsa + 8, cq, cs, kc0, hi}, sfb{rpb + (hh * 15 + drb) * 31, kr >= rsb && kr < rsb + 8, cq, cs, kc0, hi};
+            flash_compute2(f, i + 1 < nkr, nk, nk + 512, EVEN_IN, vt, qa, qb, sa, sbs, lane, sfa, sfb);
+        }
+        flash_store(AO + qta * D + hh * 64, sa.o, sa.l, lane);
+        flash_store(AO + qtb * D + hh * 64, sbs.o, sbs.l, lane);
     }
     const bf16* PW = (const bf16*)(A.ws + WS_PW);
 #pragma unroll 1
@@ -553,39 +637,51 @@
     const int gw = blockIdx.x * NWAVES + wave, NGW = G * NWAVES; const int r32 = lane & 31, hi = lane >> 5;
     constexpr int NTT = T / 32;
 #pragma unroll 1
-    for (int it = gw; it < NTT * 8; it += NGW) {
-        const int hq = it / NTT, tt = it % NTT, t0 = tt * 32, kvh = hq >> 2;
+    for (int it = gw; it < NTT * 4; it += NGW) {
+        const int hp = it / NTT, tt = it % NTT, t0 = tt * 32, hq = hp * 2, kvh = hp >> 1;
         const int L = t0 < TP ? LP : LS, pos0 = t0 & (L - 1), sb = t0 - pos0;
-        bf16x8 qf[4];
-#pragma unroll
-        for (int ds = 0; ds < 4; ++ds) qf[ds] = *(const bf16x8*)(Z + (size_t)(t0 + r32) * ODD_IN + hq * 64 + 16 * ds + 8 * hi);
-        float m = A.sink[hq] * LOG2E, l = hi == 0 ? 1.0f : 0.0f; f32x16 o[2]; o[0] = f32x16{}; o[1] = f32x16{};
+        bf16x8 qa[4], qb[4];
+#pragma unroll
+        for (int ds = 0; ds < 4; ++ds) { qa[ds] = *(const bf16x8*)(Z + (size_t)(t0 + r32) * ODD_IN + hq * 64 + 16 * ds + 8 * hi); qb[ds] = *(const bf16x8*)(Z + (size_t)(t0 + r32) * ODD_IN + hq * 64 + 64 + 16 * ds + 8 * hi); }
+        FState sa, sbs; sa.m = A.sink[hq] * LOG2E; sa.l = hi == 0 ? 1.0f : 0.0f; sa.o[0] = f32x16{}; sa.o[1] = f32x16{};
+        sbs.m = A.sink[hq + 1] * LOG2E; sbs.l = hi == 0 ? 1.0f : 0.0f; sbs.o[0] = f32x16{}; sbs.o[1] = f32x16{};
         int jlo = -(pos0 >> 5); jlo = jlo < -4 ? -4 : jlo; int jhi = (L - 32 - pos0) >> 5; jhi = jhi > 4 ? 4 : jhi;
         const bf16* kbase = Z + ((size_t)sb + pos0) * ODD_IN + 512 + kvh * 64;
-        KVFrag fa, fb;
-        flash_load(fa, kbase + (ptrdiff_t)jlo * 32 * ODD_IN, kbase + (ptrdiff_t)jlo * 32 * ODD_IN + 128, ODD_IN, lane);
+        KVFrag f;
+        flash_load(f, kbase + (ptrdiff_t)jlo * 32 * ODD_IN, kbase + (ptrdiff_t)jlo * 32 * ODD_IN + 128, ODD_IN, lane);
 #pragma unroll 1
-        for (int jt = jlo; jt <= jhi; jt += 2) {
-            if (jt + 1 <= jhi) flash_load(fb, kbase + (ptrdiff_t)(jt + 1) * 32 * ODD_IN, kbase + (ptrdiff_t)(jt + 1) * 32 * ODD_IN + 128, ODD_IN, lane);
-            { SfSWA sf{jt == -4 ? -1 : (jt == 4 ? 1 : 0), r32, hi}; flash_compute(fa, vt, qf, m, l, o, lane, sf); }
-            if (jt + 1 <= jhi) {
-                if (jt + 2 <= jhi) flash_load(fa, kbase + (ptrdiff_t)(jt + 2) * 32 * ODD_IN, kbase + (ptrdiff_t)(jt + 2) * 32 * ODD_IN + 128, ODD_IN, lane);
-                SfSWA sf{jt + 1 == 4 ? 1 : 0, r32, hi}; flash_compute(fb, vt, qf, m, l, o, lane, sf); }
-        }
-        flash_store(AO + (size_t)(t0 + r32) * D + hq * 64, o, l, lane);
-    }
-    for (size_t i = (size_t)blockIdx.x * NWAVES * 64 + tid; i < (size_t)T * 64; i += (size_t)G * NWAVES * 64) {
-        const int t = (int)(i >> 6), c = (int)(i & 63) * 8; const int L = t < TP ? LP : LS, pos = t & (L - 1);
-        const bf16* zr = Z + (size_t)t * ODD_IN; const v4u bg = *(const v4u*)(zr + 768 + c);
-        float cv[8]; { const f32x4 b0 = *(const f32x4*)(A.conv_b + c), b1 = *(const f32x4*)(A.conv_b + c + 4); cv[0] = b0.x; cv[1] = b0.y; cv[2] = b0.z; cv[3] = b0.w; cv[4] = b1.x; cv[5] = b1.y; cv[6] = b1.z; cv[7] = b1.w; }
-#pragma unroll
-        for (int j = 0; j < 3; ++j) { const int tp = pos + j - 1; if (tp < 0 || tp >= L) continue;
-            const bf16* zp = zr + (ptrdiff_t)(j - 1) * ODD_IN; const v4u cgv = *(const v4u*)(zp + 1280 + c), xv = *(const v4u*)(zp + 1792 + c);
-            const f32x4 w0 = *(const f32x4*)(A.conv_w + j * 512 + c), w1 = *(const f32x4*)(A.conv_w + j * 512 + c + 4);
-            cv[0] += w0.x * (bflo(cgv.x) * bflo(xv.x)); cv[1] += w0.y * (bfhi(cgv.x) * bfhi(xv.x)); cv[2] += w0.z * (bflo(cgv.y) * bflo(xv.y)); cv[3] += w0.w * (bfhi(cgv.y) * bfhi(xv.y));
-            cv[4] += w1.x * (bflo(cgv.z) * bflo(xv.z)); cv[5] += w1.y * (bfhi(cgv.z) * bfhi(xv.z)); cv[6] += w1.z * (bflo(cgv.w) * bflo(xv.w)); cv[7] += w1.w * (bfhi(cgv.w) * bfhi(xv.w)); }
-        v4u o; o.x = pk2(bflo(bg.x) * cv[0], bfhi(bg.x) * cv[1]); o.y = pk2(bflo(bg.y) * cv[2], bfhi(bg.y) * cv[3]); o.z = pk2(bflo(bg.z) * cv[4], bfhi(bg.z) * cv[5]); o.w = pk2(bflo(bg.w) * cv[6], bfhi(bg.w) * cv[7]);
-        *(v4u*)(AO + (size_t)t * D + 512 + c) = o;
+        for (int jt = jlo; jt <= jhi; ++jt) {
+            const bf16* nk = kbase + (ptrdiff_t)(jt + 1) * 32 * ODD_IN;
+            SfSWA sf{jt == -4 ? -1 : (jt == 4 ? 1 : 0), r32, hi};
+            flash_compute2(f, jt < jhi, nk, nk + 128, ODD_IN, vt, qa, qb, sa, sbs, lane, sf, sf);
+        }
+        flash_store(AO + (size_t)(t0 + r32) * D + hq * 64, sa.o, sa.l, lane);
+        flash_store(AO + (size_t)(t0 + r32) * D + hq * 64 + 64, sbs.o, sbs.l, lane);
+    }
+    {
+        const int c = (tid & 63) * 8;
+        float wt[3][8], bs[8];
+#pragma unroll
+        for (int j = 0; j < 3; ++j) { const f32x4 w0 = *(const f32x4*)(A.conv_w + j * 512 + c), w1 = *(const f32x4*)(A.conv_w + j * 512 + c + 4);
+            wt[j][0] = w0.x; wt[j][1] = w0.y; wt[j][2] = w0.z; wt[j][3] = w0.w; wt[j][4] = w1.x; wt[j][5] = w1.y; wt[j][6] = w1.z; wt[j][7] = w1.w; }
+        { const f32x4 b0 = *(const f32x4*)(A.conv_b + c), b1 = *(const f32x4*)(A.conv_b + c + 4); bs[0] = b0.x; bs[1] = b0.y; bs[2] = b0.z; bs[3] = b0.w; bs[4] = b1.x; bs[5] = b1.y; bs[6] = b1.z; bs[7] = b1.w; }
+        const int tstride = (G * NWAVES * 64) >> 6;
+#pragma unroll 2
+        for (int t = (blockIdx.x * NWAVES * 64 + tid) >> 6; t < T; t += tstride) {
+            const int L = t < TP ? LP : LS, pos = t & (L - 1);
+            const bf16* zr = Z + (size_t)t * ODD_IN + c; const v4u bg = *(const v4u*)(zr + 768);
+            const int dm = pos > 0 ? -1 : 0, dp = pos < L - 1 ? 1 : 0; const float fm = pos > 0 ? 1.f : 0.f, fp = pos < L - 1 ? 1.f : 0.f;
+            const v4u cg0 = *(const v4u*)(zr + (ptrdiff_t)dm * ODD_IN + 1280), x0 = *(const v4u*)(zr + (ptrdiff_t)dm * ODD_IN + 1792);
+            const v4u cg1 = *(const v4u*)(zr + 1280), x1 = *(const v4u*)(zr + 1792);
+            const v4u cg2 = *(const v4u*)(zr + (ptrdiff_t)dp * ODD_IN + 1280), x2 = *(const v4u*)(zr + (ptrdiff_t)dp * ODD_IN + 1792);
+            float cv[8];
+#define CONV_E(e, lohi, comp) cv[e] = bs[e] + fm * wt[0][e] * (lohi(cg0.comp) * lohi(x0.comp)) + wt[1][e] * (lohi(cg1.comp) * lohi(x1.comp)) + fp * wt[2][e] * (lohi(cg2.comp) * lohi(x2.comp))
+            CONV_E(0, bflo, x); CONV_E(1, bfhi, x); CONV_E(2, bflo, y); CONV_E(3, bfhi, y); CONV_E(4, bflo, z); CONV_E(5, bfhi, z); CONV_E(6, bflo, w); CONV_E(7, bfhi, w);
+#undef CONV_E
+            v4u o; o.x = pg8::cvt_pk_bf16(bflo(bg.x) * cv[0], bfhi(bg.x) * cv[1]); o.y = pg8::cvt_pk_bf16(bflo(bg.y) * cv[2], bfhi(bg.y) * cv[3]);
+            o.z = pg8::cvt_pk_bf16(bflo(bg.z) * cv[4], bfhi(bg.z) * cv[5]); o.w = pg8::cvt_pk_bf16(bflo(bg.w) * cv[6], bfhi(bg.w) * cv[7]);
+            *(v4u*)(AO + (size_t)t * D + 512 + c) = o;
+        }
     }
 }
 
@@ -611,7 +707,7 @@
 
 __device__ __forceinline__ XcdBarrier xcd_barrier_post(unsigned* bar, volatile LAS unsigned* st) {
     XcdBarrier b; b.bar = bar; b.x = xb_xcc_id(); b.st = st;
-    if (threadIdx.x == 0) (void)xb_add(&bar[XB_XCNT(b.x)], 1u);
+    if (my_tid() == 0) (void)xb_add(&bar[XB_XCNT(b.x)], 1u);
     return b;
 }
 __device__ __forceinline__ void xcd_barrier_complete(unsigned* bar, unsigned x, unsigned& nloc, unsigned& nx) {
@@ -631,7 +727,7 @@
 __device__ __forceinline__ void xcd_barrier(const XcdBarrier& b) {
     asm volatile("s_waitcnt vmcnt(0)" ::: "memory");
     __syncthreads();
-    if (threadIdx.x == 0) {
+    if (my_tid() == 0) {
         unsigned* bar = b.bar;
         __builtin_amdgcn_s_waitcnt(0);
         unsigned nloc = b.st[0], nx = b.st[1];
@@ -657,69 +753,72 @@
     __syncthreads();
 }
 
-__global__ void __launch_bounds__(NWAVES * 64, 2) hybrid_fwd(Args A) {
+typedef const __attribute__((address_space(4))) Args* CArgsPtr;
+__device__ __forceinline__ CArgsPtr args_ptr() { CArgsPtr p = (CArgsPtr)__builtin_amdgcn_kernarg_segment_ptr(); asm volatile("" : "+s"(p)); return p; }
+#if defined(__HIP_DEVICE_COMPILE__)
+#define ARGS() Args A; __builtin_memcpy(&A, (const __attribute__((address_space(4))) void*)args_ptr(), sizeof(Args))
+#else
+#define ARGS() const Args A = Akern
+#endif
+#define TIDS() int tid = my_tid(); asm volatile("" : "+v"(tid)); const int lane = tid & 63, wave = __builtin_amdgcn_readfirstlane(tid >> 6); (void)lane; (void)wave
+#define GRID_BAR() do { CArgsPtr ap_ = args_ptr(); XcdBarrier xb_; xb_.bar = (unsigned*)(ap_->ws + WS_CTL); xb_.x = xb_xcc_id(); xb_.st = (volatile LAS unsigned*)(lds + 143360); xcd_barrier(xb_); } while (0)
+__global__ void __launch_bounds__(NWAVES * 64, 2) hybrid_fwd(Args Akern) {
     extern __shared__ __attribute__((aligned(16))) unsigned char lds_raw[];
     LAS unsigned char* lds = (LAS unsigned char*)lds_raw;
-    cg::grid_group grid = cg::this_grid();
-    int tid = threadIdx.x, lane = tid & 63, wave = __builtin_amdgcn_readfirstlane(tid >> 6); const int G = gridDim.x;
-    int gw = blockIdx.x * NWAVES + wave; const int NGW = G * NWAVES;
-    float* const X = A.out; const float* const mod = (const float*)(A.ws + WS_MOD);
-    bf16* const HA = (bf16*)(A.ws + WS_HA); bf16* const ZR = (bf16*)(A.ws + WS_ZR);
-    const float* cosT = (const float*)(A.ws + WS_COS); const float* sinT = (const float*)(A.ws + WS_SIN);
-
-#define RELAUNDER() do { int t_ = threadIdx.x; asm volatile("" : "+v"(t_)); tid = t_; lane = tid & 63; wave = __builtin_amdgcn_readfirstlane(tid >> 6); gw = blockIdx.x * NWAVES + wave; } while (0)
-    p0_phase(A, lds, tid, lane, wave, G);
-    { unsigned* bw = (unsigned*)(A.ws + WS_CTL); if (blockIdx.x == 0) for (int i = threadIdx.x; i < XCD_BAR_WORDS; i += NWAVES * 64) __hip_atomic_store(bw + i, 0u, __ATOMIC_RELAXED, __HIP_MEMORY_SCOPE_AGENT); }
-    volatile LAS unsigned* bst = (volatile LAS unsigned*)(lds + 143360);
-    if (threadIdx.x < 2) bst[threadIdx.x] = 0u;
-    grid.sync();
-    const XcdBarrier xbar = xcd_barrier_post((unsigned*)(A.ws + WS_CTL), bst);
-    RELAUNDER(); p1_phase(A, lds, tid, lane, wave, G);
-    xcd_barrier(xbar);
-    float* const SS = (float*)(A.ws + WS_S); const float* const GP = (const float*)(A.ws + WS_GP); bf16* const H2 = (bf16*)(A.ws + WS_H2);
+    constexpr int G = GRID;
+    { const int t0_ = threadIdx.x; if ((t0_ & 63) == 0) ((volatile LAS int*)(lds + TID_TAB_OFF))[hw_slot()] = t0_ >> 6; __syncthreads(); }
+    { ARGS(); TIDS(); p0_phase(A, lds, tid, lane, wave, G);
+      unsigned* bw = (unsigned*)(A.ws + WS_CTL); if (blockIdx.x == 0) for (int i = tid; i < XCD_BAR_WORDS; i += NWAVES * 64) __hip_atomic_store(bw + i, 0u, __ATOMIC_RELAXED, __HIP_MEMORY_SCOPE_AGENT);
+      volatile LAS unsigned* bst = (volatile LAS unsigned*)(lds + 143360);
+      if (tid < 2) bst[tid] = 0u;
+      cg::this_grid().sync();
+      (void)xcd_barrier_post((unsigned*)(A.ws + WS_CTL), bst); }
+    { ARGS(); TIDS(); p1_phase(A, lds, tid, lane, wave, G); }
+    GRID_BAR();
 #pragma unroll 1
     for (int layer = 0; layer < 2; ++layer) {
-        const float* srcA = layer == 0 ? A.x_p : X; const float* srcB = layer == 0 ? A.x_s : X + (size_t)TP * D;
         {
-            const int N = layer == 0 ? EVEN_IN : ODD_IN;
-            pg8::Gemm g{HA, (const bf16*)(A.ws + (layer == 0 ? WS_WINE : WS_WINO)), T, N, D}; pg8::StaticOrder S; S.init(T, N, G, (int)blockIdx.x);
-            pg8::EpiBf16R E{ZR, N, layer == 0 ? 0 : 640, cosT, sinT, SS + (size_t)(layer * 2) * T, (const float*)(A.ws + WS_SWIN) + (size_t)layer * NB * ODD_IN, ODD_IN};
+            ARGS(); const int N = layer == 0 ? EVEN_IN : ODD_IN;
+            pg8::Gemm g{(const bf16*)(A.ws + WS_HA), (const bf16*)(A.ws + (layer == 0 ? WS_WINE : WS_WINO)), T, N, D}; pg8::StaticOrder S; S.init(T, N, G, (int)blockIdx.x);
+            pg8::EpiBf16R E{(bf16*)(A.ws + WS_ZR), N, layer == 0 ? 0 : 640, (const float*)(A.ws + WS_COS), (const float*)(A.ws + WS_SIN), (const float*)(A.ws + WS_S) + (size_t)(layer * 2) * T, (const float*)(A.ws + WS_SWIN) + (size_t)layer * NB * ODD_IN, ODD_IN};
             pg8::gemm_phase<pg8::EpiBf16R, pg8::StaticOrder, true, true>(lds, g, S, E);
         }
-        xcd_barrier(xbar);
-        RELAUNDER();
-        if (layer == 0) even_mixer_phase(A, lds, tid, lane, wave, G); else odd_mixer_phase(A, lds, tid, lane, wave, G);
-        xcd_barrier(xbar);
+        GRID_BAR();
+        { ARGS(); TIDS(); if (layer == 0) even_mixer_phase(A, lds, tid, lane, wave, G); else odd_mixer_phase(A, lds, tid, lane, wave, G); }
+        GRID_BAR();
         {
-            pg8::Gemm g{HA, (const bf16*)(A.ws + (layer == 0 ? WS_WOE : WS_WOO)), T, D, D}; pg8::StaticOrder S; S.init(T, D, G, (int)blockIdx.x);
-            pg8::EpiRes<true> E{srcA, srcB, X, mod + (size_t)layer * NB * 6144 + 2048, SS + (size_t)(layer * 2 + 1) * T, GP + (size_t)(layer * 2 + 1) * NB * D, H2};
+            ARGS(); float* const X = A.out; const float* srcA = layer == 0 ? A.x_p : X; const float* srcB = layer == 0 ? A.x_s : X + (size_t)TP * D;
+            pg8::Gemm g{(const bf16*)(A.ws + WS_HA), (const bf16*)(A.ws + (layer == 0 ? WS_WOE : WS_WOO)), T, D, D}; pg8::StaticOrder S; S.init(T, D, G, (int)blockIdx.x);
+            pg8::EpiRes<true> E{srcA, srcB, X, (const float*)(A.ws + WS_MOD) + (size_t)layer * NB * 6144 + 2048, (float*)(A.ws + WS_S) + (size_t)(layer * 2 + 1) * T, (const float*)(A.ws + WS_GP) + (size_t)(layer * 2 + 1) * NB * D, (bf16*)(A.ws + WS_H2)};
             pg8::gemm_phase<pg8::EpiRes<true>, pg8::StaticOrder, true, true>(lds, g, S, E);
         }
-        xcd_barrier(xbar);
+        GRID_BAR();
         {
-            pg8::Gemm g{H2, (const bf16*)(A.ws + WS_W13) + (size_t)layer * 5632 * D, T, 5632, D}; pg8::StaticOrder S; S.init(T, 5632, G, (int)blockIdx.x);
-            pg8::EpiSwiGLU E{ZR, DFF, SS + (size_t)(layer * 2 + 1) * T, (const float*)(A.ws + WS_SWUP) + (size_t)layer * NB * 5632};
+            ARGS();
+            pg8::Gemm g{(const bf16*)(A.ws + WS_H2), (const bf16*)(A.ws + WS_W13) + (size_t)layer * 5632 * D, T, 5632, D}; pg8::StaticOrder S; S.init(T, 5632, G, (int)blockIdx.x);
+            pg8::EpiSwiGLU E{(bf16*)(A.ws + WS_ZR), DFF, (const float*)(A.ws + WS_S) + (size_t)(layer * 2 + 1) * T, (const float*)(A.ws + WS_SWUP) + (size_t)layer * NB * 5632};
             pg8::gemm_phase<pg8::EpiSwiGLU, pg8::StaticOrder, true, true>(lds, g, S, E);
         }
-        xcd_barrier(xbar);
+        GRID_BAR();
         {
-            pg8::Gemm g{ZR, (const bf16*)(A.ws + WS_W2) + (size_t)layer * D * DFF, T, D, DFF}; pg8::StaticOrder S; S.init(T, D, G, (int)blockIdx.x);
-            if (layer == 0) { pg8::EpiRes<true> E{X, X + (size_t)TP * D, X, mod + (size_t)layer * NB * 6144 + 5120, SS + (size_t)2 * T, GP + (size_t)2 * NB * D, HA};
+            ARGS(); float* const X = A.out; const float* gate = (const float*)(A.ws + WS_MOD) + (size_t)layer * NB * 6144 + 5120;
+            pg8::Gemm g{(const bf16*)(A.ws + WS_ZR), (const bf16*)(A.ws + WS_W2) + (size_t)layer * D * DFF, T, D, DFF}; pg8::StaticOrder S; S.init(T, D, G, (int)blockIdx.x);
+            if (layer == 0) { pg8::EpiRes<true> E{X, X + (size_t)TP * D, X, gate, (float*)(A.ws + WS_S) + (size_t)2 * T, (const float*)(A.ws + WS_GP) + (size_t)2 * NB * D, (bf16*)(A.ws + WS_HA)};
                 pg8::gemm_phase<pg8::EpiRes<true>, pg8::StaticOrder, true, true>(lds, g, S, E); }
-            else { pg8::EpiRes<false> E{X, X + (size_t)TP * D, X, mod + (size_t)layer * NB * 6144 + 5120, nullptr, nullptr, nullptr};
+            else { pg8::EpiRes<false> E{X, X + (size_t)TP * D, X, gate, nullptr, nullptr, nullptr};
                 pg8::gemm_phase<pg8::EpiRes<false>, pg8::StaticOrder, true, true>(lds, g, S, E); }
         }
-        xcd_barrier(xbar);
-    }
-    RELAUNDER();
-    for (int mrow = gw; mrow < T; mrow += NGW) {
+        GRID_BAR();
+    }
+    { ARGS(); TIDS(); float* const X = A.out; const int gw = blockIdx.x * NWAVES + wave, NGW = G * NWAVES;
+      for (int mrow = gw; mrow < T; mrow += NGW) {
         f32x4* xr = (f32x4*)(X + (size_t)mrow * D) + lane; f32x4 v[4]; float s = 0.f;
 #pragma unroll
         for (int j = 0; j < 4; ++j) { v[j] = xr[64 * j]; s += (v[j].x * v[j].x + v[j].y * v[j].y) + (v[j].z * v[j].z + v[j].w * v[j].w); }
         const float rstd = 1.f / sqrtf(wave_sum(s) * (1.f / D) + EPS);
 #pragma unroll
         for (int j = 0; j < 4; ++j) xr[64 * j] = (v[j] * rstd) * ((const f32x4*)A.final_g)[lane + 64 * j];
-    }
+      } }
 }
 
 extern "C" void kernel_launch(void* const* d_in, const int* in_sizes, int n_in, void* d_out, int out_size, void* d_ws, size_t ws_size, hipStream_t stream) {
@@ -732,6 +831,7 @@
         if (hipOccupancyMaxActiveBlocksPerMultiprocessor(&per_cu, (const void*)hybrid_fwd, NWAVES * 64, LDS_BYTES) != hipSuccess || per_cu < 1) per_cu = 1;
         (void)hipGetLastError();
         grid = cus * per_cu;
+        if (grid != GRID) { fprintf(stderr, "kernel_launch: built for a %d-workgroup resident grid, device offers %d\n", GRID, grid); grid = -1; return; }
     }
     if (grid < 0) return;
     Args a{};
```

After: 2.891 ms. 1.03x faster.
